# Optimization experiments

Hardware: AMD Instinct MI355X
Metric: run time of the kernel (lower is better)

## Reference

```python
"""Hybrid diffusion / flow-matching backbone: DEPTH consecutive layers over latent tokens with an un-noised context prefix.

Inputs:  x (BATCH, SEQ, D_MODEL) noisy latent tokens on a grid of width GRID_W (row = t // GRID_W, col = t % GRID_W);
         c (BATCH, D_MODEL) conditioning vector; ctx (BATCH, CTX_LEN, D_MODEL) context tokens;
         c_ctx (D_MODEL,) learned modulation vector used for the context tokens; per-layer weights.
Output:  (BATCH, SEQ, D_MODEL) latent stream.
Even layers: [2-D neighbourhood attention heads || bidirectional mLSTM heads] -> squared-ReLU MLP.
Odd layers:  bidirectional RWKV-7 time mixing -> squared-ReLU MLP.
Context and latent tokens share all layer weights; context only reads context.
"""
import jax
import jax.numpy as jnp
from jax import lax

D_MODEL = 1024
BATCH = 8
SEQ = 4096
DEPTH = 2

GRID_W = 64
CTX_LEN = 256

NA_HEAD_DIM = 64
NA_HEADS = (D_MODEL // 2) // NA_HEAD_DIM
NA_WIDTH = NA_HEADS * NA_HEAD_DIM
NA_KH = 8
NA_KW = 16
ML_HEAD_DIM = 128
ML_HEADS = (D_MODEL // 2) // ML_HEAD_DIM
ML_WIDTH = ML_HEADS * ML_HEAD_DIM
ML_CHUNK = 128
ML_GATE_CAP = 15.0
AB_IN_WIDTH = 3 * NA_WIDTH + 4 * ML_WIDTH + 4 * ML_HEADS
RW_HEAD_DIM = 64
RW_HEADS = D_MODEL // RW_HEAD_DIM
RW_DECAY_LORA = 64
RW_AAA_LORA = 64
RW_GATE_LORA = 160
RW_GN_EPS = 64e-5
D_FF = 4 * D_MODEL
ROPE_BASE = 10000.0
NORM_EPS = 1e-6


def rms_norm(x, eps=NORM_EPS):
    xf = x.astype(jnp.float32)
    return (xf * lax.rsqrt(jnp.mean(xf * xf, axis=-1, keepdims=True) + eps)).astype(x.dtype)


def modulate(x, shift, scale):
    return rms_norm(x) * (1.0 + scale) + shift


def split_heads(t, n_heads, head_dim):
    return t.reshape(*t.shape[:-1], n_heads, head_dim)


def adaln(cond, w, b):
    return jnp.split(jax.nn.silu(cond) @ w + b, 6, axis=-1)


def squared_relu_mlp(h, w1, w2):
    return jnp.square(jax.nn.relu(h @ w1)) @ w2


def axial_rope_angles(n_tokens, head_dim):
    pos = jnp.arange(n_tokens)
    rows = (pos // GRID_W).astype(jnp.float32)
    cols = (pos % GRID_W).astype(jnp.float32)
    n_freq = head_dim // 4
    inv_freq = ROPE_BASE ** (-jnp.arange(n_freq, dtype=jnp.float32) / n_freq)
    return rows[:, None] * inv_freq, cols[:, None] * inv_freq


def rope_rotate(x, ang):
    x1, x2 = jnp.split(x, 2, axis=-1)
    cos = jnp.cos(ang)[:, None, :].astype(x.dtype)
    sin = jnp.sin(ang)[:, None, :].astype(x.dtype)
    return jnp.concatenate([x1 * cos - x2 * sin, x1 * sin + x2 * cos], axis=-1)


def axial_rope(x, ang_r, ang_c):
    x_row, x_col = jnp.split(x, 2, axis=-1)
    return jnp.concatenate([rope_rotate(x_row, ang_r), rope_rotate(x_col, ang_c)], axis=-1)


def context_attention(q, k, v):
    s = jnp.einsum('bqhd,bkhd->bhqk', q, k).astype(jnp.float32) * (q.shape[-1] ** -0.5)
    p = jax.nn.softmax(s, axis=-1).astype(v.dtype)
    return jnp.einsum('bhqk,bkhd->bqhd', p, v)


def neighbourhood_attention(q, k, v, k_ctx, v_ctx, rpb):
    n_b, n_tok, n_h, d_h = q.shape
    rows = n_tok // GRID_W
    kh = min(NA_KH, rows)
    n_win = kh * NA_KW
    scale = d_h ** -0.5
    qg = q.reshape(n_b, rows, GRID_W, n_h, d_h)
    kg = k.reshape(n_b, rows, GRID_W, n_h, d_h)
    vg = v.reshape(n_b, rows, GRID_W, n_h, d_h)
    row_idx = jnp.arange(rows)
    row_start = jnp.clip(row_idx - kh // 2, 0, rows - kh)
    col_idx = jnp.arange(GRID_W)
    col_win = jnp.clip(col_idx - NA_KW // 2, 0, GRID_W - NA_KW)[:, None] + jnp.arange(NA_KW)[None, :]
    rpb_c = rpb[:, :, col_win - col_idx[:, None] + NA_KW - 1]

    def one_row(args):
        r, rs, q_row = args
        k_nb = lax.dynamic_slice_in_dim(kg, rs, kh, axis=1)[:, :, col_win]
        v_nb = lax.dynamic_slice_in_dim(vg, rs, kh, axis=1)[:, :, col_win]
        bias = rpb_c[:, rs + jnp.arange(kh) - r + NA_KH - 1]
        s_nb = jnp.einsum('bchd,bicjhd->bhcij', q_row, k_nb).astype(jnp.float32) * scale + jnp.transpose(bias, (0, 2, 1, 3))
        s_cx = jnp.einsum('bchd,bnhd->bhcn', q_row, k_ctx).astype(jnp.float32) * scale
        p = jax.nn.softmax(jnp.concatenate([s_nb.reshape(n_b, n_h, GRID_W, n_win), s_cx], axis=-1), axis=-1).astype(v.dtype)
        p_nb = p[..., :n_win].reshape(n_b, n_h, GRID_W, kh, NA_KW)
        return jnp.einsum('bhcij,bicjhd->bchd', p_nb, v_nb) + jnp.einsum('bhcn,bnhd->bchd', p[..., n_win:], v_ctx)

    out = lax.map(one_row, (row_idx, row_start, jnp.moveaxis(qg, 1, 0)))
    return jnp.moveaxis(out, 0, 1).reshape(n_b, n_tok, n_h, d_h)


def mlstm_chunked(q, k, v, log_i, log_f, state, with_out):
    n_b, n_h, n_t, _ = q.shape
    n_c = n_t // ML_CHUNK

    def chunks(t):
        return jnp.moveaxis(t.reshape(n_b, n_h, n_c, ML_CHUNK, *t.shape[3:]), 2, 0)

    tril = jnp.tril(jnp.ones((ML_CHUNK, ML_CHUNK), dtype=bool))

    def step(carry, inp):
        c_st, n_st, m_st = carry
        qc, kc, vc, ic, fc = inp
        b = jnp.cumsum(fc, axis=-1)
        log_d = jnp.where(tril, b[..., :, None] - b[..., None, :] + ic[..., None, :], -jnp.inf)
        log_inter = b + m_st[..., None]
        m_t = jnp.maximum(log_inter, jnp.max(log_d, axis=-1))
        m_new = m_t[..., -1]
        w_s = jnp.exp(b[..., -1:] - b + ic - m_new[..., None])
        decay = jnp.exp(b[..., -1] + m_st - m_new)
        c_new = decay[..., None, None] * c_st + jnp.einsum('bhs,bhsd,bhse->bhde', w_s, kc, vc)
        n_new = decay[..., None] * n_st + jnp.einsum('bhs,bhsd->bhd', w_s, kc)
        if not with_out:
            return (c_new, n_new, m_new), None
        d_mat = jnp.exp(log_d - m_t[..., None])
        w_inter = jnp.exp(log_inter - m_t)
        s = jnp.einsum('bhtd,bhsd->bhts', qc, kc) * d_mat
        num = jnp.einsum('bhts,bhse->bhte', s, vc) + w_inter[..., None] * jnp.einsum('bhtd,bhde->bhte', qc, c_st)
        den = jnp.sum(s, axis=-1) + w_inter * jnp.einsum('bhtd,bhd->bht', qc, n_st)
        h = num / jnp.maximum(jnp.abs(den), jnp.exp(-m_t))[..., None]
        return (c_new, n_new, m_new), h

    state, hs = lax.scan(step, state, tuple(chunks(t) for t in (q, k, v, log_i, log_f)))
    if not with_out:
        return None, state
    return jnp.moveaxis(hs, 0, 2).reshape(n_b, n_h, n_t, -1), state


def mlstm_bidir(q_l, k_l, v_l, g_l, q_c, k_c, v_c, g_c, need_ctx):
    def heads_first(t):
        return jnp.swapaxes(t, 1, 2).astype(jnp.float32)

    def gates(g):
        g = ML_GATE_CAP * jnp.tanh(g.astype(jnp.float32) / ML_GATE_CAP)
        i_f, f_f, i_b, f_b = jnp.split(jnp.swapaxes(g, 1, 2), 4, axis=1)
        return i_f, jax.nn.log_sigmoid(f_f), i_b, jax.nn.log_sigmoid(f_b)

    def flip(t):
        return jnp.flip(t, axis=2)

    n_b = q_l.shape[0]
    zero = (jnp.zeros((n_b, ML_HEADS, ML_HEAD_DIM, ML_HEAD_DIM), jnp.float32),
            jnp.zeros((n_b, ML_HEADS, ML_HEAD_DIM), jnp.float32),
            jnp.zeros((n_b, ML_HEADS), jnp.float32))
    qc, kc, vc = heads_first(q_c), heads_first(k_c), heads_first(v_c)
    if_c, lf_c, ib_c, lb_c = gates(g_c)
    hc_f, st_f = mlstm_chunked(qc, kc, vc, if_c, lf_c, zero, need_ctx)
    hc_b, st_b = mlstm_chunked(flip(qc), flip(kc), flip(vc), flip(ib_c), flip(lb_c), zero, need_ctx)
    ql, kl, vl = heads_first(q_l), heads_first(k_l), heads_first(v_l)
    if_l, lf_l, ib_l, lb_l = gates(g_l)
    hl_f, _ = mlstm_chunked(ql, kl, vl, if_l, lf_l, st_f, True)
    hl_b, _ = mlstm_chunked(flip(ql), flip(kl), flip(vl), flip(ib_l), flip(lb_l), st_b, True)
    h_lat = jnp.swapaxes(hl_f + flip(hl_b), 1, 2)
    h_ctx = jnp.swapaxes(hc_f + flip(hc_b), 1, 2) if need_ctx else None
    return h_lat, h_ctx


def ab_mixer(h_l, h_c, w_in, gate_b, q_norm, k_norm, rpb, head_norm, w_out, ang_r, ang_c, need_ctx):
    splits = [NA_WIDTH, 2 * NA_WIDTH, 3 * NA_WIDTH, 3 * NA_WIDTH + ML_WIDTH, 3 * NA_WIDTH + 2 * ML_WIDTH,
              3 * NA_WIDTH + 3 * ML_WIDTH, 3 * NA_WIDTH + 4 * ML_WIDTH]

    def project(h):
        qa, ka, va, qb, kb, vb, ob, g = jnp.split(h @ w_in, splits, axis=-1)
        qa = rms_norm(split_heads(qa, NA_HEADS, NA_HEAD_DIM)) * q_norm
        ka = rms_norm(split_heads(ka, NA_HEADS, NA_HEAD_DIM)) * k_norm
        va = split_heads(va, NA_HEADS, NA_HEAD_DIM)
        qb = split_heads(qb, ML_HEADS, ML_HEAD_DIM)
        kb = split_heads(kb, ML_HEADS, ML_HEAD_DIM) * (ML_HEAD_DIM ** -0.5)
        vb = split_heads(vb, ML_HEADS, ML_HEAD_DIM)
        return qa, ka, va, qb, kb, vb, ob, g + gate_b

    qa_l, ka_l, va_l, qb_l, kb_l, vb_l, ob_l, g_l = project(h_l)
    qa_c, ka_c, va_c, qb_c, kb_c, vb_c, ob_c, g_c = project(h_c)
    qb_l = axial_rope(qb_l, ang_r, ang_c)
    kb_l = axial_rope(kb_l, ang_r, ang_c)
    na_l = neighbourhood_attention(qa_l, ka_l, va_l, ka_c, va_c, rpb)
    ml_l, ml_c = mlstm_bidir(qb_l, kb_l, vb_l, g_l, qb_c, kb_c, vb_c, g_c, need_ctx)

    def merge(na, ml, o):
        ml = (rms_norm(ml) * head_norm).astype(o.dtype) * jax.nn.sigmoid(split_heads(o, ML_HEADS, ML_HEAD_DIM))
        cat = jnp.concatenate([na.reshape(*na.shape[:2], NA_WIDTH), ml.reshape(*ml.shape[:2], ML_WIDTH)], axis=-1)
        return cat @ w_out

    out_l = merge(na_l, ml_l, ob_l)
    out_c = merge(context_attention(qa_c, ka_c, va_c), ml_c, ob_c) if need_ctx else None
    return out_l, out_c


def centred_shift(x):
    xp = jnp.pad(x, ((0, 0), (1, 1), (0, 0)))
    return 0.5 * (xp[:, :-2] + xp[:, 2:])


def rwkv_prepare(h, mu, w_rkv, w0, w1, w2, a0, a1, a2, g1, g2, k_k, k_a):
    xx = centred_shift(h) - h
    xr, xw, xk, xv, xa, xg = h[None] + xx[None] * mu[:, None, None, :]
    r, k, v = jnp.einsum('sbtd,sde->sbte', jnp.stack([xr, xk, xv]), w_rkv)
    w_logit = w0[:, None, None, :] + jnp.einsum('zbtr,zrd->zbtd', jnp.tanh(jnp.einsum('btd,zdr->zbtr', xw, w1)), w2)
    decay = jnp.exp(-jnp.exp(-jax.nn.softplus(-w_logit.astype(jnp.float32)) - 0.5))
    a = jax.nn.sigmoid(a0[:, None, None, :] + jnp.einsum('zbtr,zrd->zbtd', jnp.einsum('btd,zdr->zbtr', xa, a1), a2))
    g = jax.nn.sigmoid(xg @ g1) @ g2
    kk = split_heads((k * k_k).astype(jnp.float32), RW_HEADS, RW_HEAD_DIM)
    kk = (kk / jnp.maximum(jnp.linalg.norm(kk, axis=-1, keepdims=True), 1e-12)).reshape(k.shape)
    k_dir = k[None] * (1.0 + (a - 1.0) * k_a)
    return r, k_dir, v, decay, -kk, kk[None] * a, g


def rwkv7_scan(r, w, k, v, a, b, state, reverse, with_out):
    def time_major(t):
        return jnp.moveaxis(split_heads(t.astype(jnp.float32), RW_HEADS, RW_HEAD_DIM), 1, 0)

    def step(s, inp):
        rt, wt, kt, vt, at, bt = inp
        sa = jnp.einsum('bhij,bhj->bhi', s, at)
        s = s * wt[:, :, None, :] + sa[..., None] * bt[:, :, None, :] + vt[..., None] * kt[:, :, None, :]
        y = jnp.einsum('bhij,bhj->bhi', s, rt) if with_out else None
        return s, y

    state, ys = lax.scan(step, state, tuple(time_major(t) for t in (r, w, k, v, a, b)), reverse=reverse)
    return (jnp.moveaxis(ys, 0, 1) if with_out else None), state


def rwkv_mixer(h_l, h_c, mu, w_rkv, w0, w1, w2, a0, a1, a2, g1, g2, k_k, k_a, r_k, lnx_w, lnx_b, w_o, need_ctx):
    lat = rwkv_prepare(h_l, mu, w_rkv, w0, w1, w2, a0, a1, a2, g1, g2, k_k, k_a)
    cxt = rwkv_prepare(h_c, mu, w_rkv, w0, w1, w2, a0, a1, a2, g1, g2, k_k, k_a)
    s0 = jnp.zeros((h_l.shape[0], RW_HEADS, RW_HEAD_DIM, RW_HEAD_DIM), jnp.float32)

    def bidir(p, s_f, s_b, with_out):
        r, k_dir, v, decay, a, b_dir, _ = p
        y_f, s_f = rwkv7_scan(r, decay[0], k_dir[0], v, a, b_dir[0], s_f, False, with_out)
        y_b, s_b = rwkv7_scan(r, decay[1], k_dir[1], v, a, b_dir[1], s_b, True, with_out)
        return y_f, y_b, s_f, s_b

    yc_f, yc_b, st_f, st_b = bidir(cxt, s0, s0, need_ctx)
    yl_f, yl_b, _, _ = bidir(lat, st_f, st_b, True)

    def readout(p, y_f, y_b):
        r, k_dir, v, _, _, _, g = p
        y = y_f + y_b
        mean = jnp.mean(y, axis=-1, keepdims=True)
        var = jnp.mean(jnp.square(y - mean), axis=-1, keepdims=True)
        y = ((y - mean) * lax.rsqrt(var + RW_GN_EPS)).reshape(r.shape) * lnx_w + lnx_b
        coef = jnp.sum(split_heads(r, RW_HEADS, RW_HEAD_DIM)[None] * split_heads(k_dir, RW_HEADS, RW_HEAD_DIM)
                       * split_heads(r_k, RW_HEADS, RW_HEAD_DIM), axis=(0, -1))[..., None]
        bonus = (coef * split_heads(v, RW_HEADS, RW_HEAD_DIM)).reshape(r.shape)
        return ((y + bonus) * g).astype(h_l.dtype) @ w_o

    out_l = readout(lat, yl_f, yl_b)
    out_c = readout(cxt, yc_f, yc_b) if need_ctx else None
    return out_l, out_c


def setup_inputs(seed: int = 0) -> dict:
    key = jax.random.key(seed)
    keys = iter(jax.random.split(key, 48))
    n_even = (DEPTH + 1) // 2
    n_odd = DEPTH // 2
    d = D_MODEL

    def normal(shape, scale):
        return scale * jax.random.normal(next(keys), shape, jnp.float32)

    def uniform(shape, lo, hi):
        return jax.random.uniform(next(keys), shape, jnp.float32, lo, hi)

    ab_gate_b = jnp.concatenate([normal((n_even, ML_HEADS), 0.1), uniform((n_even, ML_HEADS), 3.0, 6.0),
                                 normal((n_even, ML_HEADS), 0.1), uniform((n_even, ML_HEADS), 3.0, 6.0)], axis=-1)
    return {
        'x': normal((BATCH, SEQ, d), 1.0),
        'c': normal((BATCH, d), 1.0),
        'ctx': normal((BATCH, CTX_LEN, d), 1.0),
        'c_ctx': normal((d,), 1.0),
        'ada_w': normal((DEPTH, d, 6 * d), 0.5 * d ** -0.5),
        'ada_b': normal((DEPTH, 6 * d), 0.02),
        'ab_w_in': normal((n_even, d, AB_IN_WIDTH), d ** -0.5),
        'ab_gate_b': ab_gate_b,
        'na_q_norm': 1.0 + normal((n_even, NA_HEAD_DIM), 0.05),
        'na_k_norm': 1.0 + normal((n_even, NA_HEAD_DIM), 0.05),
        'na_rpb': normal((n_even, NA_HEADS, 2 * NA_KH - 1, 2 * NA_KW - 1), 0.1),
        'ml_head_norm': 1.0 + normal((n_even, ML_HEADS, ML_HEAD_DIM), 0.05),
        'ab_w_out': normal((n_even, d, d), d ** -0.5),
        'rw_mu': uniform((n_odd, 6, d), 0.0, 1.0),
        'rw_w_rkv': normal((n_odd, 3, d, d), d ** -0.5),
        'rw_w0': uniform((n_odd, 2, d), -6.0, -1.0),
        'rw_w1': normal((n_odd, 2, d, RW_DECAY_LORA), 0.1 * d ** -0.5),
        'rw_w2': normal((n_odd, 2, RW_DECAY_LORA, d), 0.1 * RW_DECAY_LORA ** -0.5),
        'rw_a0': normal((n_odd, 2, d), 0.1),
        'rw_a1': normal((n_odd, 2, d, RW_AAA_LORA), d ** -0.5),
        'rw_a2': normal((n_odd, 2, RW_AAA_LORA, d), 0.5 * RW_AAA_LORA ** -0.5),
        'rw_g1': normal((n_odd, d, RW_GATE_LORA), d ** -0.5),
        'rw_g2': normal((n_odd, RW_GATE_LORA, d), RW_GATE_LORA ** -0.5),
        'rw_k_k': 0.85 + normal((n_odd, d), 0.05),
        'rw_k_a': 1.0 + normal((n_odd, d), 0.05),
        'rw_r_k': normal((n_odd, d), 0.1),
        'rw_lnx_w': 1.0 + normal((n_odd, d), 0.05),
        'rw_lnx_b': normal((n_odd, d), 0.02),
        'rw_w_o': normal((n_odd, d, d), d ** -0.5),
        'mlp_w1': normal((DEPTH, d, D_FF), d ** -0.5),
        'mlp_w2': normal((DEPTH, D_FF, d), D_FF ** -0.5),
    }


def reference(x, c, ctx, c_ctx, ada_w, ada_b, ab_w_in, ab_gate_b, na_q_norm, na_k_norm, na_rpb, ml_head_norm,
              ab_w_out, rw_mu, rw_w_rkv, rw_w0, rw_w1, rw_w2, rw_a0, rw_a1, rw_a2, rw_g1, rw_g2, rw_k_k, rw_k_a,
              rw_r_k, rw_lnx_w, rw_lnx_b, rw_w_o, mlp_w1, mlp_w2):
    ang_r, ang_c = axial_rope_angles(x.shape[1], ML_HEAD_DIM)
    for layer in range(DEPTH):
        need_ctx = layer < DEPTH - 1
        j = layer // 2
        sh_a, sc_a, gt_a, sh_m, sc_m, gt_m = adaln(c[:, None, :], ada_w[layer], ada_b[layer])
        csh_a, csc_a, cgt_a, csh_m, csc_m, cgt_m = adaln(c_ctx, ada_w[layer], ada_b[layer])
        h_l = modulate(x, sh_a, sc_a)
        h_c = modulate(ctx, csh_a, csc_a)
        if layer % 2 == 0:
            o_l, o_c = ab_mixer(h_l, h_c, ab_w_in[j], ab_gate_b[j], na_q_norm[j], na_k_norm[j], na_rpb[j],
                                ml_head_norm[j], ab_w_out[j], ang_r, ang_c, need_ctx)
        else:
            o_l, o_c = rwkv_mixer(h_l, h_c, rw_mu[j], rw_w_rkv[j], rw_w0[j], rw_w1[j], rw_w2[j], rw_a0[j],
                                  rw_a1[j], rw_a2[j], rw_g1[j], rw_g2[j], rw_k_k[j], rw_k_a[j], rw_r_k[j],
                                  rw_lnx_w[j], rw_lnx_b[j], rw_w_o[j], need_ctx)
        x = x + gt_a * o_l
        x = x + gt_m * squared_relu_mlp(modulate(x, sh_m, sc_m), mlp_w1[layer], mlp_w2[layer])
        if need_ctx:
            ctx = ctx + cgt_a * o_c
            ctx = ctx + cgt_m * squared_relu_mlp(modulate(ctx, csh_m, csc_m), mlp_w1[layer], mlp_w2[layer])
    return x
```

## Files before the change

kernel.hip:

```cpp
#include <hip/hip_runtime.h>
#include <hip/hip_cooperative_groups.h>
#include <cstdio>
namespace cg = cooperative_groups;

#ifndef ONE_LAUNCH
#define ONE_LAUNCH 1
#endif

typedef unsigned short u16;
typedef unsigned char u8;
typedef __attribute__((ext_vector_type(8))) short s16x8;
typedef __attribute__((ext_vector_type(4))) float f32x4;

constexpr int D = 1024, NB = 8, T = 4096, CT = 256;
constexpr int ML = NB * T;
constexpr int MC = NB * CT;
constexpr int MA = ML + MC;
constexpr int NTHREADS = 512;
constexpr size_t SLOT = (size_t)MA * 1024 * 2;
constexpr size_t HALF = (size_t)MA * 512;
constexpr int LDS_BYTES = 122880;
constexpr int NPHASES = 19;

struct Params {
    const float* in[31];
    float* out;
    u16* slot[6];
    u16 *w1t[2], *w2t[2], *rkvt, *wot, *lw1t, *la1t, *lg1t, *lw2t, *la2t, *lg2t, *wint, *woutt;
    float *mod, *ropec, *ropes, *gates, *ctxres, *mbc, *mmc, *mst, *mnu, *knorm, *coef;
    u16 *hw, *ha, *hg;
    int ph_lo, ph_hi;
};

__device__ __forceinline__ u16 f2bf(float f) { unsigned u = __float_as_uint(f); u += 0x7fffu + ((u >> 16) & 1u); return (u16)(u >> 16); }
__device__ __forceinline__ float bf2f(u16 h) { return __uint_as_float(((unsigned)h) << 16); }
__device__ __forceinline__ unsigned pack2(float a, float b) { return (unsigned)f2bf(a) | ((unsigned)f2bf(b) << 16); }
__device__ __forceinline__ float lo2f(unsigned u) { return __uint_as_float(u << 16); }
__device__ __forceinline__ float hi2f(unsigned u) { return __uint_as_float(u & 0xffff0000u); }
__device__ __forceinline__ s16x8 as_frag(uint4 v) { return __builtin_bit_cast(s16x8, v); }
__device__ __forceinline__ f32x4 mfma16(s16x8 a, s16x8 b, f32x4 c) { return __builtin_amdgcn_mfma_f32_16x16x32_bf16(a, b, c, 0, 0, 0); }
__device__ __forceinline__ float sigmoidf_(float x) { return 1.f / (1.f + __expf(-x)); }
__device__ __forceinline__ float wave_sum(float v) {
#pragma unroll
    for (int o = 1; o < 64; o <<= 1) v += __shfl_xor(v, o);
    return v;
}
template <int CTRL> __device__ __forceinline__ float dppf(float x) {
    return __int_as_float(__builtin_amdgcn_update_dpp(0, __float_as_int(x), CTRL, 0xf, 0xf, true));
}
__device__ __forceinline__ float sum16(float x) {
    x += dppf<0xB1>(x); x += dppf<0x4E>(x); x += dppf<0x141>(x); x += dppf<0x140>(x);
    return x;
}
__device__ __forceinline__ float* resptr(const Params& P, int m) {
    return m < ML ? P.out + (size_t)m * 1024 : P.ctxres + (size_t)(m - ML) * 1024;
}
__device__ __forceinline__ const float* modrow(const Params& P, int layer, int m) {
    return P.mod + (size_t)(layer * 9 + (m < ML ? (m >> 12) : 8)) * 6144;
}

struct TJob { const float* src; u16* dst; int K, N, Kpad, Npad; };
__device__ __forceinline__ bool get_tjob(const Params& P, int j, TJob& t) {
    switch (j) {
    case 0: t = {P.in[6], P.wint, 1024, 3600, 1024, 3712}; return true;
    case 1: t = {P.in[12], P.woutt, 1024, 1024, 1024, 1024}; return true;
    case 2: t = {P.in[29], P.w1t[0], 1024, 4096, 1024, 4096}; return true;
    case 3: t = {P.in[29] + (size_t)1024 * 4096, P.w1t[1], 1024, 4096, 1024, 4096}; return true;
    case 4: t = {P.in[30], P.w2t[0], 4096, 1024, 4096, 1024}; return true;
    case 5: t = {P.in[30] + (size_t)1024 * 4096, P.w2t[1], 4096, 1024, 4096, 1024}; return true;
    case 6: t = {P.in[14], P.rkvt, 1024, 1024, 1024, 1024}; return true;
    case 7: t = {P.in[14] + (size_t)1024 * 1024, P.rkvt + (size_t)1024 * 1024, 1024, 1024, 1024, 1024}; return true;
    case 8: t = {P.in[14] + (size_t)2 * 1024 * 1024, P.rkvt + (size_t)2 * 1024 * 1024, 1024, 1024, 1024, 1024}; return true;
    case 9: t = {P.in[28], P.wot, 1024, 1024, 1024, 1024}; return true;
    case 10: t = {P.in[16], P.lw1t, 1024, 64, 1024, 64}; return true;
    case 11: t = {P.in[16] + 1024 * 64, P.lw1t + 64 * 1024, 1024, 64, 1024, 64}; return true;
    case 12: t = {P.in[19], P.la1t, 1024, 64, 1024, 64}; return true;
    case 13: t = {P.in[19] + 1024 * 64, P.la1t + 64 * 1024, 1024, 64, 1024, 64}; return true;
    case 14: t = {P.in[21], P.lg1t, 1024, 160, 1024, 256}; return true;
    case 15: t = {P.in[17], P.lw2t, 64, 1024, 64, 1024}; return true;
    case 16: t = {P.in[17] + 64 * 1024, P.lw2t + 1024 * 64, 64, 1024, 64, 1024}; return true;
    case 17: t = {P.in[20], P.la2t, 64, 1024, 64, 1024}; return true;
    case 18: t = {P.in[20] + 64 * 1024, P.la2t + 1024 * 64, 64, 1024, 64, 1024}; return true;
    case 19: t = {P.in[22], P.lg2t, 160, 1024, 192, 1024}; return true;
    default: return false;
    }
}

__device__ __forceinline__ void phase_prep(const Params& P, char* smem) {
    const int tid = threadIdx.x, lane = tid & 63, wave = tid >> 6;
    float* tile = (float*)smem;
    int ubase = 0;
    for (int j = 0; j < 20; ++j) {
        TJob t; get_tjob(P, j, t);
        const int kt = t.Kpad / 64, nt = t.Npad / 64, nu = kt * nt;
        int first = ((int)blockIdx.x - (ubase % (int)gridDim.x) + (int)gridDim.x) % (int)gridDim.x;
        for (int lu = first; lu < nu; lu += gridDim.x) {
            const int k0 = (lu % kt) * 64, n0 = (lu / kt) * 64;
            __syncthreads();
#pragma unroll
            for (int i = 0; i < 2; ++i) {
                int kr = (tid >> 4) + 32 * i, nc = (tid & 15) * 4;
                int k = k0 + kr, n = n0 + nc;
                float4 v = make_float4(0.f, 0.f, 0.f, 0.f);
                if (k < t.K && n < t.N) v = *(const float4*)(t.src + (size_t)k * t.N + n);
                tile[kr * 65 + nc + 0] = v.x; tile[kr * 65 + nc + 1] = v.y; tile[kr * 65 + nc + 2] = v.z; tile[kr * 65 + nc + 3] = v.w;
            }
            __syncthreads();
            {
                int n = tid >> 3, kc = (tid & 7) * 8;
                uint4 o;
                o.x = pack2(tile[(kc + 0) * 65 + n], tile[(kc + 1) * 65 + n]);
                o.y = pack2(tile[(kc + 2) * 65 + n], tile[(kc + 3) * 65 + n]);
                o.z = pack2(tile[(kc + 4) * 65 + n], tile[(kc + 5) * 65 + n]);
                o.w = pack2(tile[(kc + 6) * 65 + n], tile[(kc + 7) * 65 + n]);
                *(uint4*)(t.dst + (size_t)(n0 + n) * t.Kpad + k0 + kc) = o;
            }
        }
        ubase += nu;
    }
    if (blockIdx.x == 0) {
        for (int e = tid; e < 64 * 32; e += NTHREADS) {
            int pos = e >> 5, f = e & 31;
            float inv = powf(10000.f, -(float)f / 32.f);
            float ang = (float)pos * inv;
            P.ropec[e] = cosf(ang); P.ropes[e] = sinf(ang);
        }
    }
    const float* c = P.in[1]; const float* cctx = P.in[3];
    const int gw = blockIdx.x * 8 + wave, nw = gridDim.x * 8;
    for (int u = gw; u < 2 * 384; u += nw) {
        const int l = u / 384, n0 = (u % 384) * 16;
        const int ksub = lane >> 2, nq = lane & 3;
        const float* W = P.in[4] + (size_t)l * 1024 * 6144 + n0 + nq * 4;
        float acc[9][4];
#pragma unroll
        for (int r = 0; r < 9; ++r) { acc[r][0] = acc[r][1] = acc[r][2] = acc[r][3] = 0.f; }
#pragma unroll 4
        for (int it = 0; it < 64; ++it) {
            const int k = it * 16 + ksub;
            float4 w = *(const float4*)(W + (size_t)k * 6144);
#pragma unroll
            for (int r = 0; r < 9; ++r) {
                float cv = (r < 8) ? c[r * 1024 + k] : cctx[k];
                cv = cv / (1.f + __expf(-cv));
                acc[r][0] += cv * w.x; acc[r][1] += cv * w.y; acc[r][2] += cv * w.z; acc[r][3] += cv * w.w;
            }
        }
#pragma unroll
        for (int r = 0; r < 9; ++r)
#pragma unroll
            for (int q = 0; q < 4; ++q) {
                float v = acc[r][q];
                v += __shfl_xor(v, 4); v += __shfl_xor(v, 8); v += __shfl_xor(v, 16); v += __shfl_xor(v, 32);
                acc[r][q] = v;
            }
        if (ksub == 0) {
#pragma unroll
            for (int r = 0; r < 9; ++r)
#pragma unroll
                for (int q = 0; q < 4; ++q) {
                    int n = n0 + nq * 4 + q;
                    P.mod[(size_t)(l * 9 + r) * 6144 + n] = acc[r][q] + P.in[5][l * 6144 + n];
                }
        }
    }
}

__device__ __forceinline__ void phase_norm(const Params& P, int which, u16* dst, int nrows) {
    const int lane = threadIdx.x & 63, wave = threadIdx.x >> 6;
    const int layer = which >> 1, shc = (which & 1) ? 3 : 0;
    for (int m = blockIdx.x * 8 + wave; m < nrows; m += gridDim.x * 8) {
        const float* src;
        if (which == 0) src = (m < ML) ? P.in[0] + (size_t)m * 1024 : P.in[2] + (size_t)(m - ML) * 1024;
        else src = resptr(P, m);
        float4 v[4];
        float ss = 0.f;
#pragma unroll
        for (int i = 0; i < 4; ++i) {
            v[i] = ((const float4*)src)[lane + 64 * i];
            ss += v[i].x * v[i].x + v[i].y * v[i].y + v[i].z * v[i].z + v[i].w * v[i].w;
        }
        ss = wave_sum(ss);
        const float rinv = rsqrtf(ss * (1.f / 1024.f) + 1e-6f);
        const float* mr = modrow(P, layer, m);
#pragma unroll
        for (int i = 0; i < 4; ++i) {
            const int col = (lane + 64 * i) * 4;
            float4 sh = *(const float4*)(mr + shc * 1024 + col);
            float4 sc = *(const float4*)(mr + (shc + 1) * 1024 + col);
            uint2 o;
            o.x = pack2(v[i].x * rinv * (1.f + sc.x) + sh.x, v[i].y * rinv * (1.f + sc.y) + sh.y);
            o.y = pack2(v[i].z * rinv * (1.f + sc.z) + sh.z, v[i].w * rinv * (1.f + sc.w) + sh.w);
            *(uint2*)(dst + (size_t)m * 1024 + col) = o;
        }
    }
}

constexpr int BM = 256, BN = 128, BK = 64, LDK = 72;
enum { E_INPROJ = 1, E_OUT0, E_MLPUP, E_MLPDN, E_R, E_K, E_V, E_HW, E_HA, E_HG, E_E, E_A, E_GZ, E_RWOUT };

struct Epi {
    int mode, layer, z;
    u16* o16;
    int ldo;
};

__device__ __forceinline__ void epilogue(const Params& P, const Epi& E, int mb, int nb, f32x4 (&acc)[4][4], int lane) {
    const int quad = lane >> 4, l15 = lane & 15;
    switch (E.mode) {
    case E_INPROJ: {
        const int region = nb >> 9;
        if (region <= 1) {
            const float* nw = P.in[region == 0 ? 8 : 9];
            const float scale = region == 0 ? 0.125f : 1.f;
            u16* dst = P.slot[1] + (region == 0 ? 0 : HALF);
            const int cb = nb & 511;
#pragma unroll
            for (int i = 0; i < 4; ++i)
#pragma unroll
                for (int r = 0; r < 4; ++r) {
                    float ss = 0.f;
#pragma unroll
                    for (int j = 0; j < 4; ++j) ss += acc[i][j][r] * acc[i][j][r];
                    ss = sum16(ss);
                    const float rinv = rsqrtf(ss * (1.f / 64.f) + 1e-6f) * scale;
                    const int m = mb + i * 16 + quad * 4 + r;
#pragma unroll
                    for (int j = 0; j < 4; ++j)
                        dst[(size_t)m * 512 + cb + j * 16 + l15] = f2bf(acc[i][j][r] * rinv * nw[j * 16 + l15]);
                }
        } else if (region == 2 || region == 5) {
            const int hd = region == 2 ? 64 : 128, nh = region == 2 ? 8 : 4;
            u16* dst = region == 2 ? P.slot[2] : P.slot[4];
            const int cb = nb & 511;
#pragma unroll
            for (int i = 0; i < 4; ++i) {
                const int m = mb + i * 16 + quad * 4;
#pragma unroll
                for (int j = 0; j < 4; ++j) {
                    const int col = cb + j * 16 + l15, h = col / hd, d = col % hd;
                    uint2 o; o.x = pack2(acc[i][j][0], acc[i][j][1]); o.y = pack2(acc[i][j][2], acc[i][j][3]);
                    size_t off;
                    if (m < ML) off = ((size_t)((m >> 12) * nh + h) * hd + d) * 4096 + (m & 4095);
                    else { int mc = m - ML; off = (size_t)ML * 512 + ((size_t)((mc >> 8) * nh + h) * hd + d) * 256 + (mc & 255); }
                    *(uint2*)(dst + off) = o;
                }
            }
        } else if (region == 3 || region == 4) {
            const int cb = nb & 511;
            const bool colhalf = (cb & 64) != 0;
            const float scale = region == 4 ? 0.08838834764831845f : 1.f;
            u16* dst = region == 3 ? P.slot[2] + HALF : P.slot[3];
            u16* dstT = P.slot[3] + HALF;
#pragma unroll
            for (int i = 0; i < 4; ++i) {
                const int m0 = mb + i * 16 + quad * 4;
                float o[4][4];
#pragma unroll
                for (int r = 0; r < 4; ++r) {
                    const int m = m0 + r;
                    if (m < ML) {
                        const int t = m & 4095, pos = colhalf ? (t & 63) : (t >> 6);
#pragma unroll
                        for (int j = 0; j < 2; ++j) {
                            const int f = j * 16 + l15;
                            const float c = P.ropec[pos * 32 + f], s = P.ropes[pos * 32 + f];
                            const float x1 = acc[i][j][r] * scale, x2 = acc[i][j + 2][r] * scale;
                            o[j][r] = x1 * c - x2 * s; o[j + 2][r] = x1 * s + x2 * c;
                        }
                    } else {
#pragma unroll
                        for (int j = 0; j < 4; ++j) o[j][r] = acc[i][j][r] * scale;
                    }
                }
#pragma unroll
                for (int j = 0; j < 4; ++j) {
                    const int col = cb + j * 16 + l15;
#pragma unroll
                    for (int r = 0; r < 4; ++r) dst[(size_t)(m0 + r) * 512 + col] = f2bf(o[j][r]);
                    if (region == 4) {
                        const int h = col >> 7, d = col & 127;
                        uint2 q; q.x = pack2(o[j][0], o[j][1]); q.y = pack2(o[j][2], o[j][3]);
                        size_t off;
                        if (m0 < ML) off = ((size_t)((m0 >> 12) * 4 + h) * 128 + d) * 4096 + (m0 & 4095);
                        else { int mc = m0 - ML; off = (size_t)ML * 512 + ((size_t)((mc >> 8) * 4 + h) * 128 + d) * 256 + (mc & 255); }
                        *(uint2*)(dstT + off) = q;
                    }
                }
            }
        } else if (region == 6) {
            u16* dst = P.slot[4] + HALF;
            const int cb = nb & 511;
#pragma unroll
            for (int i = 0; i < 4; ++i)
#pragma unroll
                for (int r = 0; r < 4; ++r) {
                    const int m = mb + i * 16 + quad * 4 + r;
#pragma unroll
                    for (int j = 0; j < 4; ++j) dst[(size_t)m * 512 + cb + j * 16 + l15] = f2bf(acc[i][j][r]);
                }
        } else if (nb == 3584) {
            const float gb = P.in[7][l15];
            const bool isf = (l15 & 4) != 0;
#pragma unroll
            for (int i = 0; i < 4; ++i)
#pragma unroll
                for (int r = 0; r < 4; ++r) {
                    const int m = mb + i * 16 + quad * 4 + r;
                    float g = acc[i][0][r] + gb;
                    g = 15.f * tanhf(g * (1.f / 15.f));
                    if (isf) g = fminf(g, 0.f) - log1pf(__expf(-fabsf(g)));
                    P.gates[(size_t)m * 16 + l15] = g;
                }
        }
    } break;
    case E_OUT0: case E_MLPDN: case E_RWOUT: {
        const int gch = (E.mode == E_MLPDN) ? 5 : 2;
#pragma unroll
        for (int i = 0; i < 4; ++i)
#pragma unroll
            for (int r = 0; r < 4; ++r) {
                const int m = mb + i * 16 + quad * 4 + r;
                const float* mr = modrow(P, E.layer, m) + gch * 1024;
                float* rp = resptr(P, m);
                const float* xin = rp;
                if (E.mode == E_OUT0) xin = (m < ML) ? P.in[0] + (size_t)m * 1024 : P.in[2] + (size_t)(m - ML) * 1024;
#pragma unroll
                for (int j = 0; j < 4; ++j) {
                    const int n = nb + j * 16 + l15;
                    rp[n] = xin[n] + mr[n] * acc[i][j][r];
                }
            }
    } break;
    case E_MLPUP: case E_R: case E_V: case E_HW: case E_HA: case E_HG: {
#pragma unroll
        for (int i = 0; i < 4; ++i)
#pragma unroll
            for (int r = 0; r < 4; ++r) {
                const int m = mb + i * 16 + quad * 4 + r;
#pragma unroll
                for (int j = 0; j < 4; ++j) {
                    const int n = nb + j * 16 + l15;
                    float v = acc[i][j][r];
                    if (E.mode == E_MLPUP) { v = fmaxf(v, 0.f); v = v * v; }
                    else if (E.mode == E_HW) v = tanhf(v);
                    else if (E.mode == E_HG) v = sigmoidf_(v);
                    if (n < E.ldo) E.o16[(size_t)m * E.ldo + n] = f2bf(v);
                }
            }
    } break;
    case E_K: {
        const int hd = nb >> 6;
        const float* kk = P.in[23];
#pragma unroll
        for (int i = 0; i < 4; ++i)
#pragma unroll
            for (int r = 0; r < 4; ++r) {
                const int m = mb + i * 16 + quad * 4 + r;
                float ss = 0.f;
#pragma unroll
                for (int j = 0; j < 4; ++j) { float v = acc[i][j][r] * kk[nb + j * 16 + l15]; ss += v * v; }
                ss = sum16(ss);
                if (l15 == 0) P.knorm[(size_t)m * 16 + hd] = 1.f / fmaxf(sqrtf(ss), 1e-12f);
#pragma unroll
                for (int j = 0; j < 4; ++j) E.o16[(size_t)m * 1024 + nb + j * 16 + l15] = f2bf(acc[i][j][r]);
            }
    } break;
    case E_E: {
        const float* w0 = P.in[15] + E.z * 1024;
#pragma unroll
        for (int i = 0; i < 4; ++i)
#pragma unroll
            for (int r = 0; r < 4; ++r) {
                const int m = mb + i * 16 + quad * 4 + r;
#pragma unroll
                for (int j = 0; j < 4; ++j) {
                    const int n = nb + j * 16 + l15;
                    E.o16[(size_t)m * 1024 + n] = f2bf(sigmoidf_(w0[n] + acc[i][j][r]) * 0.6065306597126334f);
                }
            }
    } break;
    case E_A: {
        const float* a0 = P.in[18] + E.z * 1024;
        u8* dst = (u8*)P.slot[0] + (size_t)E.z * MA * 1024;
#pragma unroll
        for (int i = 0; i < 4; ++i)
#pragma unroll
            for (int r = 0; r < 4; ++r) {
                const int m = mb + i * 16 + quad * 4 + r;
#pragma unroll
                for (int j = 0; j < 4; ++j) {
                    const int n = nb + j * 16 + l15;
                    float a = sigmoidf_(a0[n] + acc[i][j][r]);
                    dst[(size_t)m * 1024 + n] = (u8)__float2int_rn(a * 255.f);
                }
            }
    } break;
    case E_GZ: {
        const int hd = nb >> 6;
        const u16* yf = P.slot[4]; const u16* yb = P.slot[5]; const u16* V = P.slot[3];
        const float* lw = P.in[26]; const float* lb = P.in[27];
#pragma unroll
        for (int i = 0; i < 4; ++i)
#pragma unroll
            for (int r = 0; r < 4; ++r) {
                const int m = mb + i * 16 + quad * 4 + r;
                float y[4], s = 0.f;
#pragma unroll
                for (int j = 0; j < 4; ++j) {
                    const size_t o = (size_t)m * 1024 + nb + j * 16 + l15;
                    y[j] = bf2f(yf[o]) + bf2f(yb[o]); s += y[j];
                }
                s = sum16(s);
                const float mean = s * (1.f / 64.f);
                float vs = 0.f;
#pragma unroll
                for (int j = 0; j < 4; ++j) { float d = y[j] - mean; vs += d * d; }
                vs = sum16(vs);
                const float rinv = rsqrtf(vs * (1.f / 64.f) + 64e-5f);
                const float cf = P.coef[(size_t)m * 16 + hd] + P.coef[(size_t)ML * 16 + (size_t)m * 16 + hd];
#pragma unroll
                for (int j = 0; j < 4; ++j) {
                    const int n = nb + j * 16 + l15;
                    float yn = (y[j] - mean) * rinv * lw[n] + lb[n];
                    float z = (yn + cf * bf2f(V[(size_t)m * 1024 + n])) * acc[i][j][r];
                    P.slot[1][(size_t)m * 1024 + n] = f2bf(z);
                }
            }
    } break;
    default: break;
    }
}

template <int AMODE>
__device__ __forceinline__ void gemm_tile(const Params& P, const u16* __restrict__ A, int lda, const u16* __restrict__ Bt, int K,
                                          int m0, int n0, const float* mu, const Epi& E, char* smem) {
    const int tid = threadIdx.x, lane = tid & 63, wave = tid >> 6;
    const int quad = lane >> 4, l15 = lane & 15;
    const int wm = wave >> 1, wn = wave & 1;
    u16* sA = (u16*)smem;
    u16* sB = sA + 2 * BM * LDK;
    const int lrow = tid >> 3, lkc = (tid & 7) * 8;
    f32x4 acc[4][4];
#pragma unroll
    for (int i = 0; i < 4; ++i)
#pragma unroll
        for (int j = 0; j < 4; ++j) acc[i][j] = (f32x4){0.f, 0.f, 0.f, 0.f};

    uint4 ra[4];
    uint4 rb0 = make_uint4(0, 0, 0, 0), rb1 = make_uint4(0, 0, 0, 0);
#pragma unroll
    for (int i = 0; i < 4; ++i) ra[i] = make_uint4(0, 0, 0, 0);
    const int nk = K / BK;
    for (int kt = -1; kt < nk; ++kt) {
        const bool more = kt + 1 < nk;
        if (more) {
            const int k0 = (kt + 1) * BK;
#pragma unroll
            for (int i = 0; i < 4; ++i) {
                const u16* p = A + (size_t)(m0 + lrow + 64 * i) * lda + k0 + lkc;
                if (!AMODE) ra[i] = *(const uint4*)p;
            }
            rb0 = *(const uint4*)(Bt + (size_t)(n0 + lrow) * K + k0 + lkc);
            rb1 = *(const uint4*)(Bt + (size_t)(n0 + lrow + 64) * K + k0 + lkc);
        }
        if (kt >= 0) {
            const u16* a = sA + (kt & 1) * BM * LDK + (wm * 64 + l15) * LDK + quad * 8;
            const u16* b = sB + (kt & 1) * BN * LDK + (wn * 64 + l15) * LDK + quad * 8;
#pragma unroll
            for (int ks = 0; ks < 2; ++ks) {
                s16x8 af[4], bfr[4];
#pragma unroll
                for (int i = 0; i < 4; ++i) af[i] = as_frag(*(const uint4*)(a + i * 16 * LDK + ks * 32));
#pragma unroll
                for (int j = 0; j < 4; ++j) bfr[j] = as_frag(*(const uint4*)(b + j * 16 * LDK + ks * 32));
#pragma unroll
                for (int i = 0; i < 4; ++i)
#pragma unroll
                    for (int j = 0; j < 4; ++j) acc[i][j] = mfma16(af[i], bfr[j], acc[i][j]);
            }
        }
        if (more) {
            const int k0 = (kt + 1) * BK, buf = (kt + 1) & 1;
            u16* a = sA + buf * BM * LDK; u16* b = sB + buf * BN * LDK;
            if (AMODE) {
                const float4 mu0 = *(const float4*)(mu + k0 + lkc), mu1 = *(const float4*)(mu + k0 + lkc + 4);
#pragma unroll 1
                for (int i = 0; i < 4; ++i) {
                    const int m = m0 + lrow + 64 * i;
                    int t, len;
                    if (m < ML) { t = m & 4095; len = 4096; } else { t = (m - ML) & 255; len = 256; }
                    const float fpv = t > 0 ? 0.5f : 0.f, fnv = t < len - 1 ? 0.5f : 0.f;
                    const u16* p = A + (size_t)m * lda + k0 + lkc;
                    const uint4 c = *(const uint4*)p;
                    const uint4 pm = *(const uint4*)(p - (t > 0 ? lda : 0));
                    const uint4 pn = *(const uint4*)(p + (t < len - 1 ? lda : 0));
                    uint4 o;
                    {
                        float c0 = lo2f(c.x), c1 = hi2f(c.x);
                        float x0 = fpv * lo2f(pm.x) + fnv * lo2f(pn.x) - c0, x1 = fpv * hi2f(pm.x) + fnv * hi2f(pn.x) - c1;
                        o.x = pack2(c0 + x0 * mu0.x, c1 + x1 * mu0.y);
                    }
                    {
                        float c0 = lo2f(c.y), c1 = hi2f(c.y);
                        float x0 = fpv * lo2f(pm.y) + fnv * lo2f(pn.y) - c0, x1 = fpv * hi2f(pm.y) + fnv * hi2f(pn.y) - c1;
                        o.y = pack2(c0 + x0 * mu0.z, c1 + x1 * mu0.w);
                    }
                    {
                        float c0 = lo2f(c.z), c1 = hi2f(c.z);
                        float x0 = fpv * lo2f(pm.z) + fnv * lo2f(pn.z) - c0, x1 = fpv * hi2f(pm.z) + fnv * hi2f(pn.z) - c1;
                        o.z = pack2(c0 + x0 * mu1.x, c1 + x1 * mu1.y);
                    }
                    {
                        float c0 = lo2f(c.w), c1 = hi2f(c.w);
                        float x0 = fpv * lo2f(pm.w) + fnv * lo2f(pn.w) - c0, x1 = fpv * hi2f(pm.w) + fnv * hi2f(pn.w) - c1;
                        o.w = pack2(c0 + x0 * mu1.z, c1 + x1 * mu1.w);
                    }
                    *(uint4*)(a + (lrow + 64 * i) * LDK + lkc) = o;
                }
            } else {
#pragma unroll
                for (int i = 0; i < 4; ++i) *(uint4*)(a + (lrow + 64 * i) * LDK + lkc) = ra[i];
            }
            *(uint4*)(b + lrow * LDK + lkc) = rb0;
            *(uint4*)(b + (lrow + 64) * LDK + lkc) = rb1;
        }
        __syncthreads();
    }
    epilogue(P, E, m0 + wm * 64, n0 + wn * 64, acc, lane);
}

struct GJob { const u16* A; int lda; const u16* Bt; int K; const float* mu; Epi E; };

__device__ __forceinline__ void rw2_job(const Params& P, int ntile, GJob& g, int& nt) {
    const int j = ntile >> 3; nt = ntile & 7;
    if (j == 0) g = {P.hw, 128, P.lw2t, 64, nullptr, {E_E, 1, 0, P.slot[4], 1024}};
    else if (j == 1) g = {P.hw + 64, 128, P.lw2t + 1024 * 64, 64, nullptr, {E_E, 1, 1, P.slot[5], 1024}};
    else if (j == 2) g = {P.ha, 128, P.la2t, 64, nullptr, {E_A, 1, 0, nullptr, 0}};
    else g = {P.ha + 64, 128, P.la2t + 1024 * 64, 64, nullptr, {E_A, 1, 1, nullptr, 0}};
}
__device__ __forceinline__ void phase_rw1(const Params& P, char* smem) {
    const int total = 28 * (MA / BM);
    for (int u = blockIdx.x; u < total; u += gridDim.x) {
        const int ntile = u % 28;
        const int jid = ntile < 24 ? (ntile >> 3) : (ntile == 24 ? 3 : (ntile == 25 ? 4 : 5));
        const int nt = ntile < 24 ? (ntile & 7) : (ntile < 26 ? 0 : ntile - 26);
        const int muidx = (0x541320 >> (4 * jid)) & 15;
        const u16* Bt = jid == 0 ? P.rkvt : jid == 1 ? P.rkvt + (size_t)1024 * 1024 : jid == 2 ? P.rkvt + (size_t)2 * 1024 * 1024
                        : jid == 3 ? P.lw1t : jid == 4 ? P.la1t : P.lg1t;
        u16* o16 = jid == 0 ? P.slot[1] : jid == 1 ? P.slot[2] : jid == 2 ? P.slot[3] : jid == 3 ? P.hw : jid == 4 ? P.ha : P.hg;
        Epi E;
        E.mode = E_R + jid; E.layer = 1; E.z = 0; E.o16 = o16; E.ldo = jid < 3 ? 1024 : (jid < 5 ? 128 : 192);
        gemm_tile<1>(P, P.slot[0], 1024, Bt, 1024, (u / 28) * BM, nt * BN, P.in[13] + muidx * 1024, E, smem);
    }
}
__device__ __forceinline__ void phase_rw2(const Params& P, char* smem) {
    const int total = 32 * (MA / BM);
    for (int u = blockIdx.x; u < total; u += gridDim.x) {
        GJob g; int nt; rw2_job(P, u % 32, g, nt);
        gemm_tile<0>(P, g.A, g.lda, g.Bt, g.K, (u / 32) * BM, nt * BN, nullptr, g.E, smem);
    }
}

__device__ __forceinline__ void gemm_single(const Params& P, const u16* A, int lda, const u16* Bt, int K, int ntn, int m_tiles, Epi E, char* smem) {
    const int total = ntn * m_tiles;
    for (int u = blockIdx.x; u < total; u += gridDim.x) {
        const int nt = u % ntn, mt = u / ntn;
        gemm_tile<0>(P, A, lda, Bt, K, mt * BM, nt * BN, nullptr, E, smem);
    }
}

__device__ __forceinline__ void na_unit(const Params& P, int b, int h, int rp, bool ctxq, int half, char* smem) {
    const int tid = threadIdx.x, lane = tid & 63, wave = tid >> 6, quad = lane >> 4, l15 = lane & 15;
    u16* sK = (u16*)smem;
    u16* sVT = sK + 64 * 72;
    float* sBias = (float*)(sVT + 64 * 72);
    const u16* QA = P.slot[1]; const u16* KA = P.slot[1] + HALF; const u16* VAT = P.slot[2];
    u16* CAT = P.slot[0];
    int qrow = 0, c = 0, m, rs_q = 0, rsA = 0, nrows = 0, cs = 0;
    if (!ctxq) {
        const int r0 = 2 * rp;
        qrow = r0 + (wave >> 2); c = (wave & 3) * 16 + l15;
        m = b * 4096 + qrow * 64 + c;
        rs_q = min(max(qrow - 4, 0), 56);
        rsA = min(max(r0 - 4, 0), 56);
        const int rsB = min(max(r0 + 1 - 4, 0), 56);
        nrows = rsB - rsA + 8;
        cs = min(max(c - 8, 0), 48);
    } else {
        m = ML + b * 256 + (half * 8 + wave) * 16 + l15;
    }
    __syncthreads();
    if (!ctxq) for (int e = tid; e < 15 * 31; e += NTHREADS) sBias[e] = P.in[10][h * 465 + e];
    s16x8 qf[2];
#pragma unroll
    for (int ks = 0; ks < 2; ++ks) qf[ks] = as_frag(*(const uint4*)(QA + (size_t)m * 512 + h * 64 + ks * 32 + quad * 8));
    float m_run = -INFINITY, l_run = 0.f;
    f32x4 o[4];
#pragma unroll
    for (int dt = 0; dt < 4; ++dt) o[dt] = (f32x4){0.f, 0.f, 0.f, 0.f};
    const int nblk = nrows + 4;
    const int lrow = tid >> 3, lch = (tid & 7) * 8;
    for (int blk = 0; blk < nblk; ++blk) {
        const bool isctx = blk >= nrows;
        __syncthreads();
        {
            const u16 *kp, *vp;
            if (!isctx) {
                const int tk = (rsA + blk) * 64;
                kp = KA + (size_t)(b * 4096 + tk + lrow) * 512 + h * 64 + lch;
                vp = VAT + ((size_t)(b * 8 + h) * 64 + lrow) * 4096 + tk + lch;
            } else {
                const int nk0 = (blk - nrows) * 64;
                kp = KA + (size_t)(ML + b * 256 + nk0 + lrow) * 512 + h * 64 + lch;
                vp = VAT + (size_t)ML * 512 + ((size_t)(b * 8 + h) * 64 + lrow) * 256 + nk0 + lch;
            }
            *(uint4*)(sK + lrow * 72 + lch) = *(const uint4*)kp;
            *(uint4*)(sVT + lrow * 72 + lch) = *(const uint4*)vp;
        }
        __syncthreads();
        const int kr = rsA + blk;
        if (!isctx && (kr < rs_q || kr >= rs_q + 8)) continue;
        f32x4 s[4];
#pragma unroll
        for (int kt = 0; kt < 4; ++kt) {
            s[kt] = (f32x4){0.f, 0.f, 0.f, 0.f};
#pragma unroll
            for (int ks = 0; ks < 2; ++ks) {
                s16x8 a = as_frag(*(const uint4*)(sK + (kt * 16 + l15) * 72 + ks * 32 + quad * 8));
                s[kt] = mfma16(a, qf[ks], s[kt]);
            }
        }
        float mx = -INFINITY;
#pragma unroll
        for (int kt = 0; kt < 4; ++kt)
#pragma unroll
            for (int r = 0; r < 4; ++r) {
                float v = s[kt][r];
                if (!isctx) {
                    const int kc = kt * 16 + quad * 4 + r;
                    const bool valid = (kc >= cs) && (kc < cs + 16);
                    v = valid ? v + sBias[(kr - qrow + 7) * 31 + (kc - c + 15)] : -INFINITY;
                }
                s[kt][r] = v; mx = fmaxf(mx, v);
            }
        mx = fmaxf(mx, __shfl_xor(mx, 16)); mx = fmaxf(mx, __shfl_xor(mx, 32));
        const float m_new = fmaxf(m_run, mx);
        const float alpha = __expf(m_run - m_new);
        m_run = m_new;
        float ps = 0.f;
#pragma unroll
        for (int kt = 0; kt < 4; ++kt)
#pragma unroll
            for (int r = 0; r < 4; ++r) { float pv = __expf(s[kt][r] - m_new); s[kt][r] = pv; ps += pv; }
        l_run = l_run * alpha + ps;
#pragma unroll
        for (int dt = 0; dt < 4; ++dt) { o[dt][0] *= alpha; o[dt][1] *= alpha; o[dt][2] *= alpha; o[dt][3] *= alpha; }
#pragma unroll
        for (int sb = 0; sb < 2; ++sb) {
            uint4 pb;
            pb.x = pack2(s[2 * sb][0], s[2 * sb][1]); pb.y = pack2(s[2 * sb][2], s[2 * sb][3]);
            pb.z = pack2(s[2 * sb + 1][0], s[2 * sb + 1][1]); pb.w = pack2(s[2 * sb + 1][2], s[2 * sb + 1][3]);
            const s16x8 bfrag = as_frag(pb);
#pragma unroll
            for (int dt = 0; dt < 4; ++dt) {
                const u16* vr = sVT + (dt * 16 + l15) * 72 + sb * 32 + quad * 4;
                uint2 lo = *(const uint2*)vr, hi = *(const uint2*)(vr + 16);
                s16x8 a = as_frag(make_uint4(lo.x, lo.y, hi.x, hi.y));
                o[dt] = mfma16(a, bfrag, o[dt]);
            }
        }
    }
    l_run += __shfl_xor(l_run, 16); l_run += __shfl_xor(l_run, 32);
    const float inv = 1.f / l_run;
#pragma unroll
    for (int dt = 0; dt < 4; ++dt) {
        uint2 q; q.x = pack2(o[dt][0] * inv, o[dt][1] * inv); q.y = pack2(o[dt][2] * inv, o[dt][3] * inv);
        *(uint2*)(CAT + (size_t)m * 1024 + h * 64 + dt * 16 + quad * 4) = q;
    }
}

struct ChunkGeo { int m0; size_t tb; int len; };
__device__ __forceinline__ ChunkGeo chunk_geo(int b, int dir, int pc) {
    ChunkGeo g;
    if (pc < 2) { int oc = dir ? 1 - pc : pc; g.m0 = ML + b * 256 + oc * 128; g.tb = oc * 128; g.len = 256; }
    else { int pp = pc - 2; int oc = dir ? 31 - pp : pp; g.m0 = b * 4096 + oc * 128; g.tb = oc * 128; g.len = 4096; }
    return g;
}
__device__ __forceinline__ size_t tbase(int b, int h, int len) {
    return len == 4096 ? (size_t)(b * 4 + h) * 128 * 4096 : (size_t)ML * 512 + (size_t)(b * 4 + h) * 128 * 256;
}

__device__ __forceinline__ void ml_c1_unit(const Params& P, int chain, int pc, char* smem) {
    const int tid = threadIdx.x, lane = tid & 63, wave = tid >> 6, quad = lane >> 4, l15 = lane & 15;
    const int dir = chain & 1, h = (chain >> 1) & 3, b = chain >> 3;
    float* sS = (float*)smem;
    float* sW = sS + 128;
    float* sRed = sW + 128;
    const ChunkGeo g = chunk_geo(b, dir, pc);
    const u16* KBT = P.slot[3] + HALF + tbase(b, h, g.len) + g.tb;
    const u16* VBT = P.slot[4] + tbase(b, h, g.len) + g.tb;
    __syncthreads();
    float gi = 0.f;
    if (tid < 128) {
        gi = P.gates[(size_t)(g.m0 + tid) * 16 + dir * 8 + h];
        sS[tid] = P.gates[(size_t)(g.m0 + tid) * 16 + dir * 8 + 4 + h];
    }
    __syncthreads();
    for (int off = 1; off < 128; off <<= 1) {
        float v = 0.f;
        if (tid < 128) { int src = dir ? tid + off : tid - off; if (src >= 0 && src < 128) v = sS[src]; }
        __syncthreads();
        if (tid < 128) sS[tid] += v;
        __syncthreads();
    }
    const float Bc = sS[dir ? 0 : 127];
    float wl = -INFINITY;
    if (tid < 128) wl = Bc - sS[tid] + gi;
    float mx = wl;
#pragma unroll
    for (int o = 1; o < 64; o <<= 1) mx = fmaxf(mx, __shfl_xor(mx, o));
    if (lane == 0 && wave < 2) sRed[wave] = mx;
    __syncthreads();
    const float Mc = fmaxf(sRed[0], sRed[1]);
    if (tid < 128) sW[tid] = __expf(wl - Mc);
    __syncthreads();
    const int e0 = (wave >> 1) * 32, d0 = (wave & 1) * 64;
    f32x4 acc[2][4];
#pragma unroll
    for (int i = 0; i < 2; ++i)
#pragma unroll
        for (int j = 0; j < 4; ++j) acc[i][j] = (f32x4){0.f, 0.f, 0.f, 0.f};
#pragma unroll
    for (int ks = 0; ks < 4; ++ks) {
        const int s0 = ks * 32 + quad * 8;
        float wv[8];
#pragma unroll
        for (int q = 0; q < 8; ++q) wv[q] = sW[s0 + q];
        s16x8 af[2], bfr[4];
#pragma unroll
        for (int i = 0; i < 2; ++i) {
            uint4 raw = *(const uint4*)(VBT + (size_t)(e0 + i * 16 + l15) * g.len + s0);
            uint4 sc;
            sc.x = pack2(lo2f(raw.x) * wv[0], hi2f(raw.x) * wv[1]); sc.y = pack2(lo2f(raw.y) * wv[2], hi2f(raw.y) * wv[3]);
            sc.z = pack2(lo2f(raw.z) * wv[4], hi2f(raw.z) * wv[5]); sc.w = pack2(lo2f(raw.w) * wv[6], hi2f(raw.w) * wv[7]);
            af[i] = as_frag(sc);
        }
#pragma unroll
        for (int j = 0; j < 4; ++j) bfr[j] = as_frag(*(const uint4*)(KBT + (size_t)(d0 + j * 16 + l15) * g.len + s0));
#pragma unroll
        for (int i = 0; i < 2; ++i)
#pragma unroll
            for (int j = 0; j < 4; ++j) acc[i][j] = mfma16(af[i], bfr[j], acc[i][j]);
    }
    u16* ST = P.slot[5] + (size_t)(chain * 34 + pc) * 16384;
#pragma unroll
    for (int i = 0; i < 2; ++i)
#pragma unroll
        for (int j = 0; j < 4; ++j)
#pragma unroll
            for (int r = 0; r < 4; ++r)
                ST[(e0 + i * 16 + quad * 4 + r) * 128 + d0 + j * 16 + l15] = f2bf(acc[i][j][r]);
    if (tid < 128) {
        float nu = 0.f;
        const u16* kr = KBT + (size_t)tid * g.len;
        for (int s = 0; s < 128; s += 8) {
            uint4 raw = *(const uint4*)(kr + s);
            nu += lo2f(raw.x) * sW[s] + hi2f(raw.x) * sW[s + 1] + lo2f(raw.y) * sW[s + 2] + hi2f(raw.y) * sW[s + 3]
                + lo2f(raw.z) * sW[s + 4] + hi2f(raw.z) * sW[s + 5] + lo2f(raw.w) * sW[s + 6] + hi2f(raw.w) * sW[s + 7];
        }
        P.mnu[(size_t)(chain * 34 + pc) * 128 + tid] = nu;
    }
    if (tid == 0) { P.mbc[chain * 34 + pc] = Bc; P.mmc[chain * 34 + pc] = Mc; }
}

__device__ __forceinline__ void phase_mix0(const Params& P, char* smem) {
    const int n_c1 = 64 * 33, n_na = 8 * 8 * 32, n_cx = 8 * 8 * 2;
    for (int u = blockIdx.x; u < n_c1 + n_na + n_cx; u += gridDim.x) {
        if (u < n_c1) ml_c1_unit(P, u / 33, u % 33, smem);
        else if (u < n_c1 + n_na) { int v = u - n_c1; na_unit(P, v >> 8, (v >> 5) & 7, v & 31, false, 0, smem); }
        else { int v = u - n_c1 - n_na; na_unit(P, v >> 4, (v >> 1) & 7, 0, true, v & 1, smem); }
    }
}

__device__ __forceinline__ void phase_mlscan(const Params& P) {
    const int tid = threadIdx.x;
    for (int u = blockIdx.x; u < 64 * 33; u += gridDim.x) {
        const int chain = u / 33, grp = u % 33;
        if (grp == 32 && tid >= 128) continue;
        const float* bc = P.mbc + chain * 34; const float* mc = P.mmc + chain * 34;
        float U[33];
        if (grp < 32) {
            u16* st = P.slot[5] + (size_t)chain * 34 * 16384 + grp * 512 + tid;
#pragma unroll
            for (int pc = 0; pc < 33; ++pc) U[pc] = bf2f(st[(size_t)pc * 16384]);
            float C = 0.f, mm = 0.f;
#pragma unroll
            for (int pc = 0; pc < 34; ++pc) {
                st[(size_t)pc * 16384] = f2bf(C);
                if (pc < 33) {
                    const float Bc = bc[pc], Mc = mc[pc];
                    const float mn = fmaxf(Bc + mm, Mc);
                    C = __expf(Bc + mm - mn) * C + __expf(Mc - mn) * U[pc];
                    mm = mn;
                }
            }
        } else {
            float* nu = P.mnu + (size_t)chain * 34 * 128 + tid;
#pragma unroll
            for (int pc = 0; pc < 33; ++pc) U[pc] = nu[pc * 128];
            float C = 0.f, mm = 0.f;
#pragma unroll
            for (int pc = 0; pc < 34; ++pc) {
                nu[pc * 128] = C;
                if (tid == 0) P.mst[chain * 34 + pc] = mm;
                if (pc < 33) {
                    const float Bc = bc[pc], Mc = mc[pc];
                    const float mn = fmaxf(Bc + mm, Mc);
                    C = __expf(Bc + mm - mn) * C + __expf(Mc - mn) * U[pc];
                    mm = mn;
                }
            }
        }
    }
}

__device__ __forceinline__ void ml_c3_unit(const Params& P, int b, int h, int cid, char* smem) {
    const int tid = threadIdx.x, lane = tid & 63, wave = tid >> 6, quad = lane >> 4, l15 = lane & 15;
    float* sB = (float*)smem;
    float* sI = sB + 256;
    float* sX = sI + 256;
    const bool isctx = cid < 2;
    const int oc = isctx ? cid : cid - 2;
    const int nseg = isctx ? 2 : 32, len = isctx ? 256 : 4096;
    const int m0 = isctx ? ML + b * 256 + oc * 128 : b * 4096 + oc * 128;
    const u16* QB = P.slot[2] + HALF; const u16* KB = P.slot[3];
    const u16* VBT = P.slot[4] + tbase(b, h, len) + oc * 128;
    const u16* OB = P.slot[4] + HALF;
    u16* CAT = P.slot[0];
    __syncthreads();
    const int sd = (tid >> 7) & 1, ss = tid & 127;
    if (tid < 256) {
        sI[tid] = P.gates[(size_t)(m0 + ss) * 16 + sd * 8 + h];
        sB[tid] = P.gates[(size_t)(m0 + ss) * 16 + sd * 8 + 4 + h];
    }
    __syncthreads();
    for (int off = 1; off < 128; off <<= 1) {
        float v = 0.f;
        if (tid < 256) { int src = sd ? ss + off : ss - off; if (src >= 0 && src < 128) v = sB[sd * 128 + src]; }
        __syncthreads();
        if (tid < 256) sB[tid] += v;
        __syncthreads();
    }
    if (tid < 256) sX[tid] = sI[tid] - sB[tid];
    __syncthreads();
    for (int off = 1; off < 128; off <<= 1) {
        float v = -INFINITY;
        if (tid < 256) { int src = sd ? ss + off : ss - off; if (src >= 0 && src < 128) v = sX[sd * 128 + src]; }
        __syncthreads();
        if (tid < 256) sX[tid] = fmaxf(sX[tid], v);
        __syncthreads();
    }
    const int t = wave * 16 + l15;
    s16x8 qf[4];
#pragma unroll
    for (int ks = 0; ks < 4; ++ks) qf[ks] = as_frag(*(const uint4*)(QB + (size_t)(m0 + t) * 512 + h * 128 + ks * 32 + quad * 8));
    float* sH = sX + 256;
    f32x4 hsum[8];
#pragma unroll 1
    for (int dir = 0; dir < 2; ++dir) {
        const int chain = (b * 4 + h) * 2 + dir;
        const int pc = (dir ? nseg - 1 - oc : oc) + (isctx ? 0 : 2);
        const float mst = P.mst[chain * 34 + pc];
        const float bt = sB[dir * 128 + t];
        const float mt = fmaxf(bt + mst, bt + sX[dir * 128 + t]);
        const float winter = __expf(bt + mst - mt);
        const u16* ST = P.slot[5] + (size_t)(chain * 34 + pc) * 16384;
        const float* NS = P.mnu + (size_t)(chain * 34 + pc) * 128;
        f32x4 acc[8];
#pragma unroll
        for (int et = 0; et < 8; ++et) {
            acc[et] = (f32x4){0.f, 0.f, 0.f, 0.f};
#pragma unroll
            for (int ks = 0; ks < 4; ++ks) {
                s16x8 a = as_frag(*(const uint4*)(ST + (et * 16 + l15) * 128 + ks * 32 + quad * 8));
                acc[et] = mfma16(a, qf[ks], acc[et]);
            }
            acc[et][0] *= winter; acc[et][1] *= winter; acc[et][2] *= winter; acc[et][3] *= winter;
        }
        float qn = 0.f;
#pragma unroll
        for (int ks = 0; ks < 4; ++ks) {
            const float* np = NS + ks * 32 + quad * 8;
#pragma unroll
            for (int q = 0; q < 8; ++q) qn += bf2f((u16)qf[ks][q]) * np[q];
        }
        qn += __shfl_xor(qn, 16); qn += __shfl_xor(qn, 32);
        float den = 0.f;
        for (int sb = 0; sb < 4; ++sb) {
            if (dir == 0 ? (2 * sb > wave) : (2 * sb + 1 < wave)) continue;
            float sv[2][4];
#pragma unroll
            for (int hh = 0; hh < 2; ++hh) {
                const int st = 2 * sb + hh;
                f32x4 a4 = (f32x4){0.f, 0.f, 0.f, 0.f};
#pragma unroll
                for (int ks = 0; ks < 4; ++ks) {
                    s16x8 a = as_frag(*(const uint4*)(KB + (size_t)(m0 + st * 16 + l15) * 512 + h * 128 + ks * 32 + quad * 8));
                    a4 = mfma16(a, qf[ks], a4);
                }
#pragma unroll
                for (int r = 0; r < 4; ++r) {
                    const int s = st * 16 + quad * 4 + r;
                    const bool valid = dir ? (s >= t) : (s <= t);
                    const float dv = valid ? __expf(bt - sB[dir * 128 + s] + sI[dir * 128 + s] - mt) : 0.f;
                    sv[hh][r] = a4[r] * dv; den += sv[hh][r];
                }
            }
            uint4 pb;
            pb.x = pack2(sv[0][0], sv[0][1]); pb.y = pack2(sv[0][2], sv[0][3]);
            pb.z = pack2(sv[1][0], sv[1][1]); pb.w = pack2(sv[1][2], sv[1][3]);
            const s16x8 bfrag = as_frag(pb);
#pragma unroll
            for (int et = 0; et < 8; ++et) {
                const u16* vr = VBT + (size_t)(et * 16 + l15) * len + sb * 32 + quad * 4;
                uint2 lo = *(const uint2*)vr, hi = *(const uint2*)(vr + 16);
                acc[et] = mfma16(as_frag(make_uint4(lo.x, lo.y, hi.x, hi.y)), bfrag, acc[et]);
            }
        }
        den += __shfl_xor(den, 16); den += __shfl_xor(den, 32);
        den += winter * qn;
        const float hs = 1.f / fmaxf(fabsf(den), __expf(-mt));
#pragma unroll
        for (int et = 0; et < 8; ++et) {
#pragma unroll
            for (int r = 0; r < 4; ++r) {
                if (dir == 0) sH[(et * 4 + r) * NTHREADS + tid] = acc[et][r] * hs;
                else hsum[et][r] = sH[(et * 4 + r) * NTHREADS + tid] + acc[et][r] * hs;
            }
        }
    }
    float sq = 0.f;
#pragma unroll
    for (int et = 0; et < 8; ++et) sq += hsum[et][0] * hsum[et][0] + hsum[et][1] * hsum[et][1] + hsum[et][2] * hsum[et][2] + hsum[et][3] * hsum[et][3];
    sq += __shfl_xor(sq, 16); sq += __shfl_xor(sq, 32);
    const float rinv = rsqrtf(sq * (1.f / 128.f) + 1e-6f);
    const float* hn = P.in[11] + h * 128;
#pragma unroll
    for (int et = 0; et < 8; ++et) {
        const int e = et * 16 + quad * 4;
        uint2 ob = *(const uint2*)(OB + (size_t)(m0 + t) * 512 + h * 128 + e);
        float o0 = hsum[et][0] * rinv * hn[e + 0] * sigmoidf_(lo2f(ob.x));
        float o1 = hsum[et][1] * rinv * hn[e + 1] * sigmoidf_(hi2f(ob.x));
        float o2 = hsum[et][2] * rinv * hn[e + 2] * sigmoidf_(lo2f(ob.y));
        float o3 = hsum[et][3] * rinv * hn[e + 3] * sigmoidf_(hi2f(ob.y));
        uint2 q; q.x = pack2(o0, o1); q.y = pack2(o2, o3);
        *(uint2*)(CAT + (size_t)(m0 + t) * 1024 + 512 + h * 128 + e) = q;
    }
}

constexpr int TB = 32;
__device__ __forceinline__ void phase_scan(const Params& P, char* smem) {
    const int tid = threadIdx.x, lane = tid & 63, wave = tid >> 6;
    float* sDec = (float*)smem;
    float* sA = sDec + TB * 64;
    float* sBb = sA + TB * 64;
    float* sKd = sBb + TB * 64;
    float* sWr = sKd + TB * 64;
    float* sV = sWr + TB * 64;
    float* sY = sV + TB * 64;
    float* sBr = sY + TB * 64;
    float* sKr = sBr + TB;
    const u16* R = P.slot[1]; const u16* K = P.slot[2]; const u16* V = P.slot[3];
    for (int chain = blockIdx.x; chain < 256; chain += gridDim.x) {
        const int z = chain & 1, hd = (chain >> 1) & 15, b = chain >> 5;
        u16* EY = P.slot[4 + z];
        const u8* AZ = (const u8*)P.slot[0] + (size_t)z * MA * 1024;
        const int sp = tid >> 4, scg = tid & 15, sn = hd * 64 + scg * 4;
        const float4 kk4 = *(const float4*)(P.in[23] + sn), ka4 = *(const float4*)(P.in[24] + sn), rk4 = *(const float4*)(P.in[25] + sn);
        const float kkv[4] = {kk4.x, kk4.y, kk4.z, kk4.w}, kav[4] = {ka4.x, ka4.y, ka4.z, ka4.w}, rkv[4] = {rk4.x, rk4.y, rk4.z, rk4.w};
        const int rg = lane >> 4, cgq = lane & 15, row0 = wave * 16 + rg * 4;
        float S[4][4];
#pragma unroll
        for (int i = 0; i < 4; ++i)
#pragma unroll
            for (int j = 0; j < 4; ++j) S[i][j] = 0.f;
        for (int blk = 0; blk < 8 + 128; ++blk) {
            const bool lat = blk >= 8;
            const int len = lat ? 4096 : 256;
            const int pos = (lat ? blk - 8 : blk) * TB + sp;
            const int tok = z ? len - 1 - pos : pos;
            const int m = lat ? b * 4096 + tok : ML + b * 256 + tok;
            __syncthreads();
            {
                const size_t o = (size_t)m * 1024 + sn;
                const uint2 r2 = *(const uint2*)(R + o), k2 = *(const uint2*)(K + o), v2 = *(const uint2*)(V + o), e2 = *(const uint2*)(EY + o);
                const unsigned a4 = *(const unsigned*)(AZ + o);
                const float kn = P.knorm[(size_t)m * 16 + hd];
                const float rv[4] = {lo2f(r2.x), hi2f(r2.x), lo2f(r2.y), hi2f(r2.y)};
                const float kv[4] = {lo2f(k2.x), hi2f(k2.x), lo2f(k2.y), hi2f(k2.y)};
                const float vv[4] = {lo2f(v2.x), hi2f(v2.x), lo2f(v2.y), hi2f(v2.y)};
                const float ev[4] = {lo2f(e2.x), hi2f(e2.x), lo2f(e2.y), hi2f(e2.y)};
                float dec[4], an[4], bb[4], kd[4], wr[4];
                float br = 0.f, kr = 0.f, cf = 0.f;
#pragma unroll
                for (int q = 0; q < 4; ++q) {
                    const float a = (float)((a4 >> (8 * q)) & 255u) * (1.f / 255.f);
                    const float kkn = kv[q] * kkv[q] * kn;
                    an[q] = -kkn; bb[q] = kkn * a;
                    kd[q] = kv[q] * (1.f + (a - 1.f) * kav[q]);
                    dec[q] = __expf(-ev[q]);
                    wr[q] = dec[q] * rv[q];
                    br += bb[q] * rv[q]; kr += kd[q] * rv[q]; cf += rv[q] * kd[q] * rkv[q];
                }
                br = sum16(br); kr = sum16(kr); cf = sum16(cf);
                const int lo = sp * 64 + scg * 4;
                *(float4*)(sDec + lo) = make_float4(dec[0], dec[1], dec[2], dec[3]);
                *(float4*)(sA + lo) = make_float4(an[0], an[1], an[2], an[3]);
                *(float4*)(sBb + lo) = make_float4(bb[0], bb[1], bb[2], bb[3]);
                *(float4*)(sKd + lo) = make_float4(kd[0], kd[1], kd[2], kd[3]);
                *(float4*)(sWr + lo) = make_float4(wr[0], wr[1], wr[2], wr[3]);
                *(float4*)(sV + lo) = make_float4(vv[0], vv[1], vv[2], vv[3]);
                if (scg == 0) {
                    sBr[sp] = br; sKr[sp] = kr;
                    if (lat) P.coef[(size_t)z * ML * 16 + (size_t)m * 16 + hd] = cf;
                }
            }
            __syncthreads();
            if (wave < 4) {
#pragma unroll 4
                for (int p = 0; p < TB; ++p) {
                    const float4 dc = *(const float4*)(sDec + p * 64 + cgq * 4);
                    const float4 a4 = *(const float4*)(sA + p * 64 + cgq * 4);
                    const float4 b4 = *(const float4*)(sBb + p * 64 + cgq * 4);
                    const float4 k4 = *(const float4*)(sKd + p * 64 + cgq * 4);
                    const float4 w4 = *(const float4*)(sWr + p * 64 + cgq * 4);
                    const float4 v4 = *(const float4*)(sV + p * 64 + row0);
                    const float br = sBr[p], kr = sKr[p];
                    const float vr[4] = {v4.x, v4.y, v4.z, v4.w};
                    float sa[4], sw[4];
#pragma unroll
                    for (int i = 0; i < 4; ++i) {
                        sa[i] = S[i][0] * a4.x + S[i][1] * a4.y + S[i][2] * a4.z + S[i][3] * a4.w;
                        sw[i] = S[i][0] * w4.x + S[i][1] * w4.y + S[i][2] * w4.z + S[i][3] * w4.w;
                    }
#pragma unroll
                    for (int i = 0; i < 4; ++i) { sa[i] = sum16(sa[i]); sw[i] = sum16(sw[i]); }
#pragma unroll
                    for (int i = 0; i < 4; ++i) {
                        S[i][0] = S[i][0] * dc.x + (sa[i] * b4.x + vr[i] * k4.x);
                        S[i][1] = S[i][1] * dc.y + (sa[i] * b4.y + vr[i] * k4.y);
                        S[i][2] = S[i][2] * dc.z + (sa[i] * b4.z + vr[i] * k4.z);
                        S[i][3] = S[i][3] * dc.w + (sa[i] * b4.w + vr[i] * k4.w);
                    }
                    if (lat && cgq == 0)
                        *(float4*)(sY + p * 64 + row0) = make_float4(sw[0] + sa[0] * br + vr[0] * kr, sw[1] + sa[1] * br + vr[1] * kr,
                                                                     sw[2] + sa[2] * br + vr[2] * kr, sw[3] + sa[3] * br + vr[3] * kr);
                }
            }
            __syncthreads();
            if (lat) {
                const float4 y4 = *(const float4*)(sY + sp * 64 + scg * 4);
                uint2 q; q.x = pack2(y4.x, y4.y); q.y = pack2(y4.z, y4.w);
                *(uint2*)(EY + (size_t)m * 1024 + sn) = q;
            }
        }
    }
}

__device__ __forceinline__ void do_phase(const Params& P, const int ph, char* smem) {
        switch (ph) {
        case 0: phase_prep(P, smem); break;
        case 1: phase_norm(P, 0, P.slot[0], MA); break;
        case 2: { Epi E{E_INPROJ, 0, 0, nullptr, 0}; gemm_single(P, P.slot[0], 1024, P.wint, 1024, 29, MA / BM, E, smem); } break;
        case 3: phase_mix0(P, smem); break;
        case 4: phase_mlscan(P); break;
        case 5: for (int u = blockIdx.x; u < 8 * 4 * 34; u += gridDim.x) ml_c3_unit(P, u / 136, (u / 34) & 3, u % 34, smem); break;
        case 6: { Epi E{E_OUT0, 0, 0, nullptr, 0}; gemm_single(P, P.slot[0], 1024, P.woutt, 1024, 8, MA / BM, E, smem); } break;
        case 7: phase_norm(P, 1, P.slot[0], MA); break;
        case 8: { Epi E{E_MLPUP, 0, 0, P.slot[1], 4096}; gemm_single(P, P.slot[0], 1024, P.w1t[0], 1024, 32, MA / BM, E, smem); } break;
        case 9: { Epi E{E_MLPDN, 0, 0, nullptr, 0}; gemm_single(P, P.slot[1], 4096, P.w2t[0], 4096, 8, MA / BM, E, smem); } break;
        case 10: phase_norm(P, 2, P.slot[0], MA); break;
        case 11: phase_rw1(P, smem); break;
        case 12: phase_rw2(P, smem); break;
        case 13: phase_scan(P, smem); break;
        case 14: { Epi E{E_GZ, 1, 0, nullptr, 0}; gemm_single(P, P.hg, 192, P.lg2t, 192, 8, ML / BM, E, smem); } break;
        case 15: { Epi E{E_RWOUT, 1, 0, nullptr, 0}; gemm_single(P, P.slot[1], 1024, P.wot, 1024, 8, ML / BM, E, smem); } break;
        case 16: phase_norm(P, 3, P.slot[0], ML); break;
        case 17: { Epi E{E_MLPUP, 1, 0, P.slot[1], 4096}; gemm_single(P, P.slot[0], 1024, P.w1t[1], 1024, 32, ML / BM, E, smem); } break;
        case 18: { Epi E{E_MLPDN, 1, 0, nullptr, 0}; gemm_single(P, P.slot[1], 4096, P.w2t[1], 4096, 8, ML / BM, E, smem); } break;
        default: break;
        }
}

__global__ void __launch_bounds__(NTHREADS) mega(Params P) {
    extern __shared__ __align__(16) char smem[];
#if ONE_LAUNCH
    cg::grid_group grid = cg::this_grid();
#define PH(n) do_phase(P, n, smem); grid.sync();
    PH(0) PH(1) PH(2) PH(3) PH(4) PH(5) PH(6) PH(7) PH(8) PH(9) PH(10) PH(11) PH(12) PH(13) PH(14) PH(15) PH(16) PH(17)
    do_phase(P, 18, smem);
#undef PH
#else
    do_phase(P, P.ph_lo, smem);
#endif
}

extern "C" void kernel_launch(void* const* d_in, const int* in_sizes, int n_in, void* d_out, int out_size, void* d_ws, size_t ws_size,
                              hipStream_t stream) {
    static int grid = 0;
    if (grid == 0) {
        int dev = 0, cus = 0, per_cu = 0;
        hipGetDevice(&dev);
        hipDeviceGetAttribute(&cus, hipDeviceAttributeMultiprocessorCount, dev);
        hipFuncSetAttribute((const void*)mega, hipFuncAttributeMaxDynamicSharedMemorySize, LDS_BYTES);
        hipOccupancyMaxActiveBlocksPerMultiprocessor(&per_cu, (const void*)mega, NTHREADS, LDS_BYTES);
        if (per_cu < 1) { fprintf(stderr, "occupancy query says %d blocks/CU\n", per_cu); per_cu = 1; }
        grid = cus;
        if (grid <= 0) grid = 256;
    }
    Params P{};
    for (int i = 0; i < 31; ++i) P.in[i] = (const float*)d_in[i];
    P.out = (float*)d_out;
    char* w = (char*)d_ws;
    size_t off = 0;
    auto take = [&](size_t bytes) { char* p = w + off; off += (bytes + 255) & ~(size_t)255; return p; };
    for (int i = 0; i < 6; ++i) P.slot[i] = (u16*)take(SLOT);
    P.w1t[1] = (u16*)take((size_t)4096 * 1024 * 2);
    P.w2t[1] = (u16*)take((size_t)4096 * 1024 * 2);
    P.rkvt = (u16*)take((size_t)3 * 1024 * 1024 * 2);
    P.wot = (u16*)take((size_t)1024 * 1024 * 2);
    P.lw1t = (u16*)take(128 * 1024 * 2);
    P.la1t = (u16*)take(128 * 1024 * 2);
    P.lg1t = (u16*)take(256 * 1024 * 2);
    P.lw2t = (u16*)take(2 * 1024 * 64 * 2);
    P.la2t = (u16*)take(2 * 1024 * 64 * 2);
    P.lg2t = (u16*)take(1024 * 192 * 2);
    P.mod = (float*)take(2 * 9 * 6144 * 4);
    P.ropec = (float*)take(64 * 32 * 4);
    P.ropes = (float*)take(64 * 32 * 4);
    const size_t ov = off;
    P.wint = (u16*)take((size_t)3712 * 1024 * 2);
    P.woutt = (u16*)take((size_t)1024 * 1024 * 2);
    P.w1t[0] = (u16*)take((size_t)4096 * 1024 * 2);
    P.w2t[0] = (u16*)take((size_t)4096 * 1024 * 2);
    P.gates = (float*)take((size_t)MA * 16 * 4);
    P.ctxres = (float*)take((size_t)MC * 1024 * 4);
    P.mbc = (float*)take(64 * 34 * 4);
    P.mmc = (float*)take(64 * 34 * 4);
    P.mst = (float*)take(64 * 34 * 4);
    P.mnu = (float*)take((size_t)64 * 34 * 128 * 4);
    const size_t end0 = off;
    off = ov;
    P.knorm = (float*)take((size_t)MA * 16 * 4);
    P.coef = (float*)take((size_t)2 * ML * 16 * 4);
    P.hw = (u16*)take((size_t)MA * 128 * 2);
    P.ha = (u16*)take((size_t)MA * 128 * 2);
    P.hg = (u16*)take((size_t)MA * 192 * 2);
    const size_t end1 = off;
    const size_t need = end0 > end1 ? end0 : end1;
    if (need > ws_size || n_in != 31) { fprintf(stderr, "kernel_launch: need %zu bytes of ws, have %zu (n_in %d)\n", need, ws_size, n_in); return; }
#if ONE_LAUNCH
    P.ph_lo = 0; P.ph_hi = NPHASES;
    void* args[] = {&P};
    hipError_t e = hipLaunchCooperativeKernel((const void*)mega, dim3(grid), dim3(NTHREADS), args, LDS_BYTES, stream);
    if (e != hipSuccess) fprintf(stderr, "cooperative launch failed: %s\n", hipGetErrorString(e));
#else
    for (int ph = 0; ph < NPHASES; ++ph) {
        P.ph_lo = ph; P.ph_hi = ph + 1;
        hipLaunchKernelGGL(mega, dim3(grid), dim3(NTHREADS), LDS_BYTES, stream, P);
    }
#endif
}
```

Baseline: 7.403 ms.

## Widen GEMM tiles to 256x256 and split RWKV gate-norm into a separate phase

Doubles the GEMM block N tile from 128 to 256, so each wave holds two 64x64 accumulator sets. The second set is parked in LDS during the epilogue to limit register pressure, and all tile counts and padded weight sizes are adjusted to match. The fused E_GZ epilogue (group norm plus gating) is replaced by a plain gate GEMM writing to slot 2, followed by a new elementwise phase_z pass over tokens. This adds one grid sync and an extra round trip through memory. Scheduling barriers and opaque threadIdx reads are added to steer register allocation. The larger tiles aim to raise MFMA reuse per loaded byte, at the risk of register spills, fewer tiles per CU and load imbalance.

Result: faster. 6.594 ms (-10.9%).

```diff
diff --git a/kernel.hip b/kernel.hip
--- a/kernel.hip
+++ b/kernel.hip
@@ -19,7 +19,7 @@
 constexpr int NTHREADS = 512;
 constexpr size_t SLOT = (size_t)MA * 1024 * 2;
 constexpr size_t HALF = (size_t)MA * 512;
-constexpr int LDS_BYTES = 122880;
+constexpr int LDS_BYTES = 147456;
 constexpr int NPHASES = 19;
 
 struct Params {
@@ -32,6 +32,7 @@
     int ph_lo, ph_hi;
 };
 
+__device__ __forceinline__ int get_tid() { int t = (int)threadIdx.x; asm volatile("" : "+v"(t)); return t; }
 __device__ __forceinline__ u16 f2bf(float f) { unsigned u = __float_as_uint(f); u += 0x7fffu + ((u >> 16) & 1u); return (u16)(u >> 16); }
 __device__ __forceinline__ float bf2f(u16 h) { return __uint_as_float(((unsigned)h) << 16); }
 __device__ __forceinline__ unsigned pack2(float a, float b) { return (unsigned)f2bf(a) | ((unsigned)f2bf(b) << 16); }
@@ -62,7 +63,7 @@
 struct TJob { const float* src; u16* dst; int K, N, Kpad, Npad; };
 __device__ __forceinline__ bool get_tjob(const Params& P, int j, TJob& t) {
     switch (j) {
-    case 0: t = {P.in[6], P.wint, 1024, 3600, 1024, 3712}; return true;
+    case 0: t = {P.in[6], P.wint, 1024, 3600, 1024, 3840}; return true;
     case 1: t = {P.in[12], P.woutt, 1024, 1024, 1024, 1024}; return true;
     case 2: t = {P.in[29], P.w1t[0], 1024, 4096, 1024, 4096}; return true;
     case 3: t = {P.in[29] + (size_t)1024 * 4096, P.w1t[1], 1024, 4096, 1024, 4096}; return true;
@@ -87,7 +88,7 @@
 }
 
 __device__ __forceinline__ void phase_prep(const Params& P, char* smem) {
-    const int tid = threadIdx.x, lane = tid & 63, wave = tid >> 6;
+    const int tid = get_tid(), lane = tid & 63, wave = tid >> 6;
     float* tile = (float*)smem;
     int ubase = 0;
     for (int j = 0; j < 20; ++j) {
@@ -167,7 +168,7 @@
 }
 
 __device__ __forceinline__ void phase_norm(const Params& P, int which, u16* dst, int nrows) {
-    const int lane = threadIdx.x & 63, wave = threadIdx.x >> 6;
+    const int lane = get_tid() & 63, wave = get_tid() >> 6;
     const int layer = which >> 1, shc = (which & 1) ? 3 : 0;
     for (int m = blockIdx.x * 8 + wave; m < nrows; m += gridDim.x * 8) {
         const float* src;
@@ -196,7 +197,7 @@
     }
 }
 
-constexpr int BM = 256, BN = 128, BK = 64, LDK = 72;
+constexpr int BM = 256, BN = 256, BK = 64, LDK = 72;
 enum { E_INPROJ = 1, E_OUT0, E_MLPUP, E_MLPDN, E_R, E_K, E_V, E_HW, E_HA, E_HG, E_E, E_A, E_GZ, E_RWOUT };
 
 struct Epi {
@@ -218,7 +219,7 @@
 #pragma unroll
             for (int i = 0; i < 4; ++i)
 #pragma unroll
-                for (int r = 0; r < 4; ++r) {
+                for (int r = 0; r < 4; ++r) { __builtin_amdgcn_sched_barrier(0);
                     float ss = 0.f;
 #pragma unroll
                     for (int j = 0; j < 4; ++j) ss += acc[i][j][r] * acc[i][j][r];
@@ -257,7 +258,7 @@
                 const int m0 = mb + i * 16 + quad * 4;
                 float o[4][4];
 #pragma unroll
-                for (int r = 0; r < 4; ++r) {
+                for (int r = 0; r < 4; ++r) { __builtin_amdgcn_sched_barrier(0);
                     const int m = m0 + r;
                     if (m < ML) {
                         const int t = m & 4095, pos = colhalf ? (t & 63) : (t >> 6);
@@ -294,7 +295,7 @@
 #pragma unroll
             for (int i = 0; i < 4; ++i)
 #pragma unroll
-                for (int r = 0; r < 4; ++r) {
+                for (int r = 0; r < 4; ++r) { __builtin_amdgcn_sched_barrier(0);
                     const int m = mb + i * 16 + quad * 4 + r;
 #pragma unroll
                     for (int j = 0; j < 4; ++j) dst[(size_t)m * 512 + cb + j * 16 + l15] = f2bf(acc[i][j][r]);
@@ -305,7 +306,7 @@
 #pragma unroll
             for (int i = 0; i < 4; ++i)
 #pragma unroll
-                for (int r = 0; r < 4; ++r) {
+                for (int r = 0; r < 4; ++r) { __builtin_amdgcn_sched_barrier(0);
                     const int m = mb + i * 16 + quad * 4 + r;
                     float g = acc[i][0][r] + gb;
                     g = 15.f * tanhf(g * (1.f / 15.f));
@@ -319,7 +320,7 @@
 #pragma unroll
         for (int i = 0; i < 4; ++i)
 #pragma unroll
-            for (int r = 0; r < 4; ++r) {
+            for (int r = 0; r < 4; ++r) { __builtin_amdgcn_sched_barrier(0);
                 const int m = mb + i * 16 + quad * 4 + r;
                 const float* mr = modrow(P, E.layer, m) + gch * 1024;
                 float* rp = resptr(P, m);
@@ -336,7 +337,7 @@
 #pragma unroll
         for (int i = 0; i < 4; ++i)
 #pragma unroll
-            for (int r = 0; r < 4; ++r) {
+            for (int r = 0; r < 4; ++r) { __builtin_amdgcn_sched_barrier(0);
                 const int m = mb + i * 16 + quad * 4 + r;
 #pragma unroll
                 for (int j = 0; j < 4; ++j) {
@@ -355,7 +356,7 @@
 #pragma unroll
         for (int i = 0; i < 4; ++i)
 #pragma unroll
-            for (int r = 0; r < 4; ++r) {
+            for (int r = 0; r < 4; ++r) { __builtin_amdgcn_sched_barrier(0);
                 const int m = mb + i * 16 + quad * 4 + r;
                 float ss = 0.f;
 #pragma unroll
@@ -371,7 +372,7 @@
 #pragma unroll
         for (int i = 0; i < 4; ++i)
 #pragma unroll
-            for (int r = 0; r < 4; ++r) {
+            for (int r = 0; r < 4; ++r) { __builtin_amdgcn_sched_barrier(0);
                 const int m = mb + i * 16 + quad * 4 + r;
 #pragma unroll
                 for (int j = 0; j < 4; ++j) {
@@ -386,7 +387,7 @@
 #pragma unroll
         for (int i = 0; i < 4; ++i)
 #pragma unroll
-            for (int r = 0; r < 4; ++r) {
+            for (int r = 0; r < 4; ++r) { __builtin_amdgcn_sched_barrier(0);
                 const int m = mb + i * 16 + quad * 4 + r;
 #pragma unroll
                 for (int j = 0; j < 4; ++j) {
@@ -396,38 +397,6 @@
                 }
             }
     } break;
-    case E_GZ: {
-        const int hd = nb >> 6;
-        const u16* yf = P.slot[4]; const u16* yb = P.slot[5]; const u16* V = P.slot[3];
-        const float* lw = P.in[26]; const float* lb = P.in[27];
-#pragma unroll
-        for (int i = 0; i < 4; ++i)
-#pragma unroll
-            for (int r = 0; r < 4; ++r) {
-                const int m = mb + i * 16 + quad * 4 + r;
-                float y[4], s = 0.f;
-#pragma unroll
-                for (int j = 0; j < 4; ++j) {
-                    const size_t o = (size_t)m * 1024 + nb + j * 16 + l15;
-                    y[j] = bf2f(yf[o]) + bf2f(yb[o]); s += y[j];
-                }
-                s = sum16(s);
-                const float mean = s * (1.f / 64.f);
-                float vs = 0.f;
-#pragma unroll
-                for (int j = 0; j < 4; ++j) { float d = y[j] - mean; vs += d * d; }
-                vs = sum16(vs);
-                const float rinv = rsqrtf(vs * (1.f / 64.f) + 64e-5f);
-                const float cf = P.coef[(size_t)m * 16 + hd] + P.coef[(size_t)ML * 16 + (size_t)m * 16 + hd];
-#pragma unroll
-                for (int j = 0; j < 4; ++j) {
-                    const int n = nb + j * 16 + l15;
-                    float yn = (y[j] - mean) * rinv * lw[n] + lb[n];
-                    float z = (yn + cf * bf2f(V[(size_t)m * 1024 + n])) * acc[i][j][r];
-                    P.slot[1][(size_t)m * 1024 + n] = f2bf(z);
-                }
-            }
-    } break;
     default: break;
     }
 }
@@ -435,49 +404,57 @@
 template <int AMODE>
 __device__ __forceinline__ void gemm_tile(const Params& P, const u16* __restrict__ A, int lda, const u16* __restrict__ Bt, int K,
                                           int m0, int n0, const float* mu, const Epi& E, char* smem) {
-    const int tid = threadIdx.x, lane = tid & 63, wave = tid >> 6;
+    const int tid = get_tid(), lane = tid & 63, wave = tid >> 6;
     const int quad = lane >> 4, l15 = lane & 15;
     const int wm = wave >> 1, wn = wave & 1;
     u16* sA = (u16*)smem;
     u16* sB = sA + 2 * BM * LDK;
     const int lrow = tid >> 3, lkc = (tid & 7) * 8;
-    f32x4 acc[4][4];
-#pragma unroll
-    for (int i = 0; i < 4; ++i)
-#pragma unroll
-        for (int j = 0; j < 4; ++j) acc[i][j] = (f32x4){0.f, 0.f, 0.f, 0.f};
-
-    uint4 ra[4];
-    uint4 rb0 = make_uint4(0, 0, 0, 0), rb1 = make_uint4(0, 0, 0, 0);
-#pragma unroll
-    for (int i = 0; i < 4; ++i) ra[i] = make_uint4(0, 0, 0, 0);
-    const int nk = K / BK;
+    f32x4 acc[2][4][4];
+#pragma unroll
+    for (int h = 0; h < 2; ++h)
+#pragma unroll
+        for (int i = 0; i < 4; ++i)
+#pragma unroll
+            for (int j = 0; j < 4; ++j) acc[h][i][j] = (f32x4){0.f, 0.f, 0.f, 0.f};
+
+    uint4 ra0 = make_uint4(0, 0, 0, 0), ra1 = ra0, ra2 = ra0, ra3 = ra0;
+    uint4 rb0 = ra0, rb1 = ra0, rb2 = ra0, rb3 = ra0;
+    int nk = K / BK;
+    asm volatile("" : "+s"(nk));
     for (int kt = -1; kt < nk; ++kt) {
         const bool more = kt + 1 < nk;
         if (more) {
             const int k0 = (kt + 1) * BK;
-#pragma unroll
-            for (int i = 0; i < 4; ++i) {
-                const u16* p = A + (size_t)(m0 + lrow + 64 * i) * lda + k0 + lkc;
-                if (!AMODE) ra[i] = *(const uint4*)p;
-            }
-            rb0 = *(const uint4*)(Bt + (size_t)(n0 + lrow) * K + k0 + lkc);
-            rb1 = *(const uint4*)(Bt + (size_t)(n0 + lrow + 64) * K + k0 + lkc);
+            if (!AMODE) {
+                const u16* p = A + (size_t)(m0 + lrow) * lda + k0 + lkc;
+                ra0 = *(const uint4*)p; ra1 = *(const uint4*)(p + (size_t)64 * lda);
+                ra2 = *(const uint4*)(p + (size_t)128 * lda); ra3 = *(const uint4*)(p + (size_t)192 * lda);
+            }
+            if (!AMODE) {
+                const u16* q = Bt + (size_t)(n0 + lrow) * K + k0 + lkc;
+                rb0 = *(const uint4*)q; rb1 = *(const uint4*)(q + (size_t)64 * K);
+                rb2 = *(const uint4*)(q + (size_t)128 * K); rb3 = *(const uint4*)(q + (size_t)192 * K);
+            }
         }
         if (kt >= 0) {
             const u16* a = sA + (kt & 1) * BM * LDK + (wm * 64 + l15) * LDK + quad * 8;
-            const u16* b = sB + (kt & 1) * BN * LDK + (wn * 64 + l15) * LDK + quad * 8;
+            const u16* b = sB + (kt & 1) * BN * LDK + (wn * 128 + l15) * LDK + quad * 8;
 #pragma unroll
             for (int ks = 0; ks < 2; ++ks) {
-                s16x8 af[4], bfr[4];
+                s16x8 af[4];
 #pragma unroll
                 for (int i = 0; i < 4; ++i) af[i] = as_frag(*(const uint4*)(a + i * 16 * LDK + ks * 32));
 #pragma unroll
-                for (int j = 0; j < 4; ++j) bfr[j] = as_frag(*(const uint4*)(b + j * 16 * LDK + ks * 32));
-#pragma unroll
-                for (int i = 0; i < 4; ++i)
-#pragma unroll
-                    for (int j = 0; j < 4; ++j) acc[i][j] = mfma16(af[i], bfr[j], acc[i][j]);
+                for (int h = 0; h < 2; ++h) {
+                    s16x8 bfr[4];
+#pragma unroll
+                    for (int j = 0; j < 4; ++j) bfr[j] = as_frag(*(const uint4*)(b + (h * 64 + j * 16) * LDK + ks * 32));
+#pragma unroll
+                    for (int i = 0; i < 4; ++i)
+#pragma unroll
+                        for (int j = 0; j < 4; ++j) acc[h][i][j] = mfma16(af[i], bfr[j], acc[h][i][j]);
+                }
             }
         }
         if (more) {
@@ -492,6 +469,7 @@
                     if (m < ML) { t = m & 4095; len = 4096; } else { t = (m - ML) & 255; len = 256; }
                     const float fpv = t > 0 ? 0.5f : 0.f, fnv = t < len - 1 ? 0.5f : 0.f;
                     const u16* p = A + (size_t)m * lda + k0 + lkc;
+                    const uint4 bq = *(const uint4*)(Bt + (size_t)(n0 + lrow + 64 * i) * K + k0 + lkc);
                     const uint4 c = *(const uint4*)p;
                     const uint4 pm = *(const uint4*)(p - (t > 0 ? lda : 0));
                     const uint4 pn = *(const uint4*)(p + (t < len - 1 ? lda : 0));
@@ -517,48 +495,73 @@
                         o.w = pack2(c0 + x0 * mu1.z, c1 + x1 * mu1.w);
                     }
                     *(uint4*)(a + (lrow + 64 * i) * LDK + lkc) = o;
+                    *(uint4*)(b + (lrow + 64 * i) * LDK + lkc) = bq;
                 }
             } else {
-#pragma unroll
-                for (int i = 0; i < 4; ++i) *(uint4*)(a + (lrow + 64 * i) * LDK + lkc) = ra[i];
-            }
-            *(uint4*)(b + lrow * LDK + lkc) = rb0;
-            *(uint4*)(b + (lrow + 64) * LDK + lkc) = rb1;
+                *(uint4*)(a + lrow * LDK + lkc) = ra0; *(uint4*)(a + (lrow + 64) * LDK + lkc) = ra1;
+                *(uint4*)(a + (lrow + 128) * LDK + lkc) = ra2; *(uint4*)(a + (lrow + 192) * LDK + lkc) = ra3;
+            }
+            if (!AMODE) {
+                *(uint4*)(b + lrow * LDK + lkc) = rb0; *(uint4*)(b + (lrow + 64) * LDK + lkc) = rb1;
+                *(uint4*)(b + (lrow + 128) * LDK + lkc) = rb2; *(uint4*)(b + (lrow + 192) * LDK + lkc) = rb3;
+            }
         }
         __syncthreads();
     }
-    epilogue(P, E, m0 + wm * 64, n0 + wn * 64, acc, lane);
+    int lane_e = lane;
+    asm volatile("" : "+v"(lane_e));
+    {
+        float* park = (float*)smem;
+#pragma unroll
+        for (int i = 0; i < 4; ++i)
+#pragma unroll
+            for (int j = 0; j < 4; ++j)
+#pragma unroll
+                for (int r = 0; r < 4; ++r) park[((i * 4 + j) * 4 + r) * NTHREADS + tid] = acc[1][i][j][r];
+        __builtin_amdgcn_sched_barrier(0);
+        epilogue(P, E, m0 + (lane_e >> 6) * 0 + wm * 64, n0 + wn * 128, acc[0], lane_e);
+        __builtin_amdgcn_sched_barrier(0);
+#pragma unroll
+        for (int i = 0; i < 4; ++i)
+#pragma unroll
+            for (int j = 0; j < 4; ++j)
+#pragma unroll
+                for (int r = 0; r < 4; ++r) acc[0][i][j][r] = park[((i * 4 + j) * 4 + r) * NTHREADS + tid];
+        __builtin_amdgcn_sched_barrier(0);
+        epilogue(P, E, m0 + wm * 64, n0 + wn * 128 + 64, acc[0], lane_e);
+        __syncthreads();
+    }
 }
 
 struct GJob { const u16* A; int lda; const u16* Bt; int K; const float* mu; Epi E; };
 
 __device__ __forceinline__ void rw2_job(const Params& P, int ntile, GJob& g, int& nt) {
-    const int j = ntile >> 3; nt = ntile & 7;
+    const int j = ntile >> 2; nt = ntile & 3;
     if (j == 0) g = {P.hw, 128, P.lw2t, 64, nullptr, {E_E, 1, 0, P.slot[4], 1024}};
     else if (j == 1) g = {P.hw + 64, 128, P.lw2t + 1024 * 64, 64, nullptr, {E_E, 1, 1, P.slot[5], 1024}};
     else if (j == 2) g = {P.ha, 128, P.la2t, 64, nullptr, {E_A, 1, 0, nullptr, 0}};
     else g = {P.ha + 64, 128, P.la2t + 1024 * 64, 64, nullptr, {E_A, 1, 1, nullptr, 0}};
 }
 __device__ __forceinline__ void phase_rw1(const Params& P, char* smem) {
-    const int total = 28 * (MA / BM);
+    const int total = 15 * (MA / BM);
     for (int u = blockIdx.x; u < total; u += gridDim.x) {
-        const int ntile = u % 28;
-        const int jid = ntile < 24 ? (ntile >> 3) : (ntile == 24 ? 3 : (ntile == 25 ? 4 : 5));
-        const int nt = ntile < 24 ? (ntile & 7) : (ntile < 26 ? 0 : ntile - 26);
+        const int ntile = u % 15;
+        const int jid = ntile < 12 ? (ntile >> 2) : ntile - 9;
+        const int nt = ntile < 12 ? (ntile & 3) : 0;
         const int muidx = (0x541320 >> (4 * jid)) & 15;
         const u16* Bt = jid == 0 ? P.rkvt : jid == 1 ? P.rkvt + (size_t)1024 * 1024 : jid == 2 ? P.rkvt + (size_t)2 * 1024 * 1024
                         : jid == 3 ? P.lw1t : jid == 4 ? P.la1t : P.lg1t;
         u16* o16 = jid == 0 ? P.slot[1] : jid == 1 ? P.slot[2] : jid == 2 ? P.slot[3] : jid == 3 ? P.hw : jid == 4 ? P.ha : P.hg;
         Epi E;
         E.mode = E_R + jid; E.layer = 1; E.z = 0; E.o16 = o16; E.ldo = jid < 3 ? 1024 : (jid < 5 ? 128 : 192);
-        gemm_tile<1>(P, P.slot[0], 1024, Bt, 1024, (u / 28) * BM, nt * BN, P.in[13] + muidx * 1024, E, smem);
+        gemm_tile<1>(P, P.slot[0], 1024, Bt, 1024, (u / 15) * BM, nt * BN, P.in[13] + muidx * 1024, E, smem);
     }
 }
 __device__ __forceinline__ void phase_rw2(const Params& P, char* smem) {
-    const int total = 32 * (MA / BM);
+    const int total = 16 * (MA / BM);
     for (int u = blockIdx.x; u < total; u += gridDim.x) {
-        GJob g; int nt; rw2_job(P, u % 32, g, nt);
-        gemm_tile<0>(P, g.A, g.lda, g.Bt, g.K, (u / 32) * BM, nt * BN, nullptr, g.E, smem);
+        GJob g; int nt; rw2_job(P, u % 16, g, nt);
+        gemm_tile<0>(P, g.A, g.lda, g.Bt, g.K, (u / 16) * BM, nt * BN, nullptr, g.E, smem);
     }
 }
 
@@ -571,7 +574,7 @@
 }
 
 __device__ __forceinline__ void na_unit(const Params& P, int b, int h, int rp, bool ctxq, int half, char* smem) {
-    const int tid = threadIdx.x, lane = tid & 63, wave = tid >> 6, quad = lane >> 4, l15 = lane & 15;
+    const int tid = get_tid(), lane = tid & 63, wave = tid >> 6, quad = lane >> 4, l15 = lane & 15;
     u16* sK = (u16*)smem;
     u16* sVT = sK + 64 * 72;
     float* sBias = (float*)(sVT + 64 * 72);
@@ -692,7 +695,7 @@
 }
 
 __device__ __forceinline__ void ml_c1_unit(const Params& P, int chain, int pc, char* smem) {
-    const int tid = threadIdx.x, lane = tid & 63, wave = tid >> 6, quad = lane >> 4, l15 = lane & 15;
+    const int tid = get_tid(), lane = tid & 63, wave = tid >> 6, quad = lane >> 4, l15 = lane & 15;
     const int dir = chain & 1, h = (chain >> 1) & 3, b = chain >> 3;
     float* sS = (float*)smem;
     float* sW = sS + 128;
@@ -784,7 +787,7 @@
 }
 
 __device__ __forceinline__ void phase_mlscan(const Params& P) {
-    const int tid = threadIdx.x;
+    const int tid = get_tid();
     for (int u = blockIdx.x; u < 64 * 33; u += gridDim.x) {
         const int chain = u / 33, grp = u % 33;
         if (grp == 32 && tid >= 128) continue;
@@ -826,7 +829,7 @@
 }
 
 __device__ __forceinline__ void ml_c3_unit(const Params& P, int b, int h, int cid, char* smem) {
-    const int tid = threadIdx.x, lane = tid & 63, wave = tid >> 6, quad = lane >> 4, l15 = lane & 15;
+    const int tid = get_tid(), lane = tid & 63, wave = tid >> 6, quad = lane >> 4, l15 = lane & 15;
     float* sB = (float*)smem;
     float* sI = sB + 256;
     float* sX = sI + 256;
@@ -961,7 +964,7 @@
 
 constexpr int TB = 32;
 __device__ __forceinline__ void phase_scan(const Params& P, char* smem) {
-    const int tid = threadIdx.x, lane = tid & 63, wave = tid >> 6;
+    const int tid = get_tid(), lane = tid & 63, wave = tid >> 6;
     float* sDec = (float*)smem;
     float* sA = sDec + TB * 64;
     float* sBb = sA + TB * 64;
@@ -1068,27 +1071,72 @@
     }
 }
 
+__device__ __forceinline__ void phase_z(const Params& P) {
+    const int lane = get_tid() & 63, wave = get_tid() >> 6;
+    const int n0 = lane * 16, hd = lane >> 2;
+    float lw[16], lb[16];
+#pragma unroll
+    for (int q = 0; q < 16; ++q) { lw[q] = P.in[26][n0 + q]; lb[q] = P.in[27][n0 + q]; }
+    const u16* YF = P.slot[4]; const u16* YB = P.slot[5]; const u16* V = P.slot[3]; const u16* G = P.slot[2];
+    u16* Z = P.slot[1];
+    for (int m = blockIdx.x * 8 + wave; m < ML; m += gridDim.x * 8) {
+        const size_t o = (size_t)m * 1024 + n0;
+        const uint4 f0 = *(const uint4*)(YF + o), f1 = *(const uint4*)(YF + o + 8);
+        const uint4 b0 = *(const uint4*)(YB + o), b1 = *(const uint4*)(YB + o + 8);
+        const uint4 v0 = *(const uint4*)(V + o), v1 = *(const uint4*)(V + o + 8);
+        const uint4 g0 = *(const uint4*)(G + o), g1 = *(const uint4*)(G + o + 8);
+        const float cf = P.coef[(size_t)m * 16 + hd] + P.coef[(size_t)ML * 16 + (size_t)m * 16 + hd];
+        const unsigned fw[8] = {f0.x, f0.y, f0.z, f0.w, f1.x, f1.y, f1.z, f1.w};
+        const unsigned bw[8] = {b0.x, b0.y, b0.z, b0.w, b1.x, b1.y, b1.z, b1.w};
+        const unsigned vw[8] = {v0.x, v0.y, v0.z, v0.w, v1.x, v1.y, v1.z, v1.w};
+        const unsigned gw[8] = {g0.x, g0.y, g0.z, g0.w, g1.x, g1.y, g1.z, g1.w};
+        float y[16], s = 0.f;
+#pragma unroll
+        for (int q = 0; q < 8; ++q) {
+            y[2 * q] = lo2f(fw[q]) + lo2f(bw[q]); y[2 * q + 1] = hi2f(fw[q]) + hi2f(bw[q]);
+            s += y[2 * q] + y[2 * q + 1];
+        }
+        s += dppf<0xB1>(s); s += dppf<0x4E>(s);
+        const float mean = s * (1.f / 64.f);
+        float vs = 0.f;
+#pragma unroll
+        for (int q = 0; q < 16; ++q) { const float d = y[q] - mean; vs += d * d; }
+        vs += dppf<0xB1>(vs); vs += dppf<0x4E>(vs);
+        const float rinv = rsqrtf(vs * (1.f / 64.f) + 64e-5f);
+        unsigned ow[8];
+#pragma unroll
+        for (int q = 0; q < 8; ++q) {
+            const float z0 = ((y[2 * q] - mean) * rinv * lw[2 * q] + lb[2 * q] + cf * lo2f(vw[q])) * lo2f(gw[q]);
+            const float z1 = ((y[2 * q + 1] - mean) * rinv * lw[2 * q + 1] + lb[2 * q + 1] + cf * hi2f(vw[q])) * hi2f(gw[q]);
+            ow[q] = pack2(z0, z1);
+        }
+        *(uint4*)(Z + o) = make_uint4(ow[0], ow[1], ow[2], ow[3]);
+        *(uint4*)(Z + o + 8) = make_uint4(ow[4], ow[5], ow[6], ow[7]);
+    }
+}
+
 __device__ __forceinline__ void do_phase(const Params& P, const int ph, char* smem) {
         switch (ph) {
         case 0: phase_prep(P, smem); break;
         case 1: phase_norm(P, 0, P.slot[0], MA); break;
-        case 2: { Epi E{E_INPROJ, 0, 0, nullptr, 0}; gemm_single(P, P.slot[0], 1024, P.wint, 1024, 29, MA / BM, E, smem); } break;
+        case 2: { Epi E{E_INPROJ, 0, 0, nullptr, 0}; gemm_single(P, P.slot[0], 1024, P.wint, 1024, 15, MA / BM, E, smem); } break;
         case 3: phase_mix0(P, smem); break;
         case 4: phase_mlscan(P); break;
         case 5: for (int u = blockIdx.x; u < 8 * 4 * 34; u += gridDim.x) ml_c3_unit(P, u / 136, (u / 34) & 3, u % 34, smem); break;
-        case 6: { Epi E{E_OUT0, 0, 0, nullptr, 0}; gemm_single(P, P.slot[0], 1024, P.woutt, 1024, 8, MA / BM, E, smem); } break;
+        case 6: { Epi E{E_OUT0, 0, 0, nullptr, 0}; gemm_single(P, P.slot[0], 1024, P.woutt, 1024, 4, MA / BM, E, smem); } break;
         case 7: phase_norm(P, 1, P.slot[0], MA); break;
-        case 8: { Epi E{E_MLPUP, 0, 0, P.slot[1], 4096}; gemm_single(P, P.slot[0], 1024, P.w1t[0], 1024, 32, MA / BM, E, smem); } break;
-        case 9: { Epi E{E_MLPDN, 0, 0, nullptr, 0}; gemm_single(P, P.slot[1], 4096, P.w2t[0], 4096, 8, MA / BM, E, smem); } break;
+        case 8: { Epi E{E_MLPUP, 0, 0, P.slot[1], 4096}; gemm_single(P, P.slot[0], 1024, P.w1t[0], 1024, 16, MA / BM, E, smem); } break;
+        case 9: { Epi E{E_MLPDN, 0, 0, nullptr, 0}; gemm_single(P, P.slot[1], 4096, P.w2t[0], 4096, 4, MA / BM, E, smem); } break;
         case 10: phase_norm(P, 2, P.slot[0], MA); break;
         case 11: phase_rw1(P, smem); break;
         case 12: phase_rw2(P, smem); break;
         case 13: phase_scan(P, smem); break;
-        case 14: { Epi E{E_GZ, 1, 0, nullptr, 0}; gemm_single(P, P.hg, 192, P.lg2t, 192, 8, ML / BM, E, smem); } break;
-        case 15: { Epi E{E_RWOUT, 1, 0, nullptr, 0}; gemm_single(P, P.slot[1], 1024, P.wot, 1024, 8, ML / BM, E, smem); } break;
+        case 14: { Epi E{E_HA, 1, 0, P.slot[2], 1024}; gemm_single(P, P.hg, 192, P.lg2t, 192, 4, ML / BM, E, smem); } break;
+        case 19: phase_z(P); break;
+        case 15: { Epi E{E_RWOUT, 1, 0, nullptr, 0}; gemm_single(P, P.slot[1], 1024, P.wot, 1024, 4, ML / BM, E, smem); } break;
         case 16: phase_norm(P, 3, P.slot[0], ML); break;
-        case 17: { Epi E{E_MLPUP, 1, 0, P.slot[1], 4096}; gemm_single(P, P.slot[0], 1024, P.w1t[1], 1024, 32, ML / BM, E, smem); } break;
-        case 18: { Epi E{E_MLPDN, 1, 0, nullptr, 0}; gemm_single(P, P.slot[1], 4096, P.w2t[1], 4096, 8, ML / BM, E, smem); } break;
+        case 17: { Epi E{E_MLPUP, 1, 0, P.slot[1], 4096}; gemm_single(P, P.slot[0], 1024, P.w1t[1], 1024, 16, ML / BM, E, smem); } break;
+        case 18: { Epi E{E_MLPDN, 1, 0, nullptr, 0}; gemm_single(P, P.slot[1], 4096, P.w2t[1], 4096, 4, ML / BM, E, smem); } break;
         default: break;
         }
 }
@@ -1098,7 +1146,7 @@
 #if ONE_LAUNCH
     cg::grid_group grid = cg::this_grid();
 #define PH(n) do_phase(P, n, smem); grid.sync();
-    PH(0) PH(1) PH(2) PH(3) PH(4) PH(5) PH(6) PH(7) PH(8) PH(9) PH(10) PH(11) PH(12) PH(13) PH(14) PH(15) PH(16) PH(17)
+    PH(0) PH(1) PH(2) PH(3) PH(4) PH(5) PH(6) PH(7) PH(8) PH(9) PH(10) PH(11) PH(12) PH(13) PH(14) PH(19) PH(15) PH(16) PH(17)
     do_phase(P, 18, smem);
 #undef PH
 #else
@@ -1130,8 +1178,8 @@
     P.w2t[1] = (u16*)take((size_t)4096 * 1024 * 2);
     P.rkvt = (u16*)take((size_t)3 * 1024 * 1024 * 2);
     P.wot = (u16*)take((size_t)1024 * 1024 * 2);
-    P.lw1t = (u16*)take(128 * 1024 * 2);
-    P.la1t = (u16*)take(128 * 1024 * 2);
+    P.lw1t = (u16*)take(256 * 1024 * 2);
+    P.la1t = (u16*)take(256 * 1024 * 2);
     P.lg1t = (u16*)take(256 * 1024 * 2);
     P.lw2t = (u16*)take(2 * 1024 * 64 * 2);
     P.la2t = (u16*)take(2 * 1024 * 64 * 2);
@@ -1140,7 +1188,7 @@
     P.ropec = (float*)take(64 * 32 * 4);
     P.ropes = (float*)take(64 * 32 * 4);
     const size_t ov = off;
-    P.wint = (u16*)take((size_t)3712 * 1024 * 2);
+    P.wint = (u16*)take((size_t)3840 * 1024 * 2);
     P.woutt = (u16*)take((size_t)1024 * 1024 * 2);
     P.w1t[0] = (u16*)take((size_t)4096 * 1024 * 2);
     P.w2t[0] = (u16*)take((size_t)4096 * 1024 * 2);
```
